# Optimization experiments

Hardware: AMD Instinct MI355X
Metric: run time of the kernel (lower is better)

The kernel has to match this reference:

```python
"""Two layers of a hybrid diffusion / flow-matching backbone over latent tokens with an un-noised context prefix.

Each layer: adaLN-modulated sandwich-RMSNorm token-mixing sub-layer (parallel head groups: S5 complex-diagonal SSM |
FNet 2-D Fourier | 2-D neighbourhood attention, sharing ONE input projection and ONE output projection), then an
adaLN-modulated sandwich-RMSNorm SwiGLU FFN. Context tokens go through the same weights, modulated by c_ctx.

Inputs: x (BATCH, SEQ, D_MODEL), c (BATCH, D_MODEL), ctx (BATCH, CTX_LEN, D_MODEL), c_ctx (D_MODEL,), per-layer weights
stacked on a leading DEPTH axis. Output: latent stream (BATCH, SEQ, D_MODEL).
"""
import math
import jax, jax.numpy as jnp
from jax import lax
import numpy as np

D_MODEL = 1024
BATCH = 2
SEQ = 8192
DEPTH = 2

GRID_W = 64
CTX_LEN = 256
SSM_WIDTH = 3 * D_MODEL // 8
SSM_GROUP = 16
SSM_GROUPS = SSM_WIDTH // SSM_GROUP
SSM_STATE = 64
FNET_WIDTH = D_MODEL // 4
FNET_GROUPS = 4
FNET_GROUP = FNET_WIDTH // FNET_GROUPS
HEAD_DIM = 64
NA_WIDTH = 3 * D_MODEL // 8
NA_HEADS = NA_WIDTH // HEAD_DIM
IN_WIDTH = SSM_WIDTH + FNET_WIDTH + 3 * NA_WIDTH
NA_ROWS_MAX = 8
NA_COLS = 16
RPB_ROWS = 2 * NA_ROWS_MAX - 1
RPB_COLS = 2 * NA_COLS - 1
ROPE_BASE = 10000.0
D_FF = -(-8 * D_MODEL // (3 * 256)) * 256
EPS = 1e-6


def rmsnorm(x, g):
    x32 = x.astype(jnp.float32)
    y = x32 * lax.rsqrt(jnp.mean(x32 * x32, axis=-1, keepdims=True) + EPS)
    return (y * g.astype(jnp.float32)).astype(x.dtype)


def modulate(x, shift, scale):
    return x * (1 + scale) + shift


def axial_rope(x, row, col):
    half = HEAD_DIM // 2
    quarter = half // 2
    freqs = ROPE_BASE ** (-jnp.arange(quarter, dtype=jnp.float32) / quarter)

    def rot(xs, pos):
        ang = pos.astype(jnp.float32)[:, None] * freqs
        cos = jnp.cos(ang)[None, :, None, :]
        sin = jnp.sin(ang)[None, :, None, :]
        x1, x2 = xs[..., :quarter], xs[..., quarter:]
        return jnp.concatenate([x1 * cos - x2 * sin, x2 * cos + x1 * sin], axis=-1)

    x32 = x.astype(jnp.float32)
    return jnp.concatenate([rot(x32[..., :half], row), rot(x32[..., half:], col)], axis=-1).astype(x.dtype)


def ssm_discretise(a_re, a_im, log_dt, b_re, b_im):
    lam = lax.complex(a_re.astype(jnp.float32), a_im.astype(jnp.float32))
    dt = jnp.exp(log_dt.astype(jnp.float32))[:, None]
    lam_bar = jnp.exp(lam * dt)
    bmat = lax.complex(b_re.astype(jnp.float32), b_im.astype(jnp.float32))
    b_bar = ((lam_bar - 1) / lam)[..., None] * bmat
    return lam_bar, b_bar


def ssm_scan(lam_bar, bu, h0, reverse):
    if h0 is not None:
        edge = -1 if reverse else 0
        bu = bu.at[:, edge].add(lam_bar * h0)
    a = jnp.broadcast_to(lam_bar, bu.shape)

    def combine(e1, e2):
        a1, b1 = e1
        a2, b2 = e2
        return a1 * a2, a2 * b1 + b2

    _, h = lax.associative_scan(combine, (a, bu), axis=1, reverse=reverse)
    return h


def s5_mixer(u, uc, a_re, a_im, log_dt, b_re, b_im, c_re, c_im, d_skip, w_glu, need_ctx_out):
    B, L, _ = u.shape
    Lc = uc.shape[1]
    u32 = u.astype(jnp.float32)
    uc32 = uc.astype(jnp.float32)
    ug = u32.reshape(B, L, SSM_GROUPS, SSM_GROUP).astype(jnp.complex64)
    ucg = uc32.reshape(B, Lc, SSM_GROUPS, SSM_GROUP).astype(jnp.complex64)
    dsk = d_skip.astype(jnp.float32)
    y = u32 * dsk
    yc = uc32 * dsk if need_ctx_out else None
    for direction in range(2):
        rev = direction == 1
        lam_bar, b_bar = ssm_discretise(a_re[direction], a_im[direction], log_dt[direction],
                                        b_re[direction], b_im[direction])
        cmat = lax.complex(c_re[direction].astype(jnp.float32), c_im[direction].astype(jnp.float32))
        hc = ssm_scan(lam_bar, jnp.einsum('gph,blgh->blgp', b_bar, ucg), None, rev)
        h0 = hc[:, 0] if rev else hc[:, -1]
        h = ssm_scan(lam_bar, jnp.einsum('gph,blgh->blgp', b_bar, ug), h0, rev)
        y = y + jnp.einsum('ghp,blgp->blgh', cmat, h).real.reshape(B, L, SSM_WIDTH)
        if need_ctx_out:
            yc = yc + jnp.einsum('ghp,blgp->blgh', cmat, hc).real.reshape(B, Lc, SSM_WIDTH)

    def glu(z):
        z = jax.nn.gelu(z).astype(u.dtype)
        return z * jax.nn.sigmoid(z @ w_glu)

    return glu(y), (glu(yc) if need_ctx_out else None)


def fnet_mixer(f, w_fourier):
    B, L, _ = f.shape
    fg = f.astype(jnp.float32).reshape(B, L, FNET_GROUPS, FNET_GROUP)
    mixed = jnp.fft.fft2(fg, axes=(1, 3), norm="ortho").real.reshape(B, L, FNET_WIDTH)
    return mixed.astype(f.dtype) @ w_fourier


def na_latent(q, k, v, kc, vc, rpb):
    B, L, H, d = q.shape
    R = L // GRID_W
    wr = min(NA_ROWS_MAX, R)
    nwin = wr * NA_COLS
    qg = q.reshape(B, R, GRID_W, H, d)
    kg = k.reshape(B, R, GRID_W, H, d)
    vg = v.reshape(B, R, GRID_W, H, d)
    cols = jnp.arange(GRID_W)
    col_start = jnp.clip(cols - NA_COLS // 2, 0, GRID_W - NA_COLS)
    col_idx = col_start[:, None] + jnp.arange(NA_COLS)
    dc = col_idx - cols[:, None] + (NA_COLS - 1)
    scale = d ** -0.5

    def row_block(args):
        r, q_row = args
        rs = jnp.clip(r - wr // 2, 0, R - wr)
        k_rows = lax.dynamic_slice_in_dim(kg, rs, wr, axis=1)
        v_rows = lax.dynamic_slice_in_dim(vg, rs, wr, axis=1)
        k_win = k_rows[:, :, col_idx]
        v_win = v_rows[:, :, col_idx]
        dr = rs + jnp.arange(wr) - r + (NA_ROWS_MAX - 1)
        bias = rpb[:, dr[:, None, None], dc[None]]
        bias = jnp.transpose(bias, (0, 2, 1, 3)).astype(jnp.float32)
        s_win = jnp.einsum('bqhd,bwqkhd->bhqwk', q_row, k_win).astype(jnp.float32) * scale + bias[None]
        s_win = s_win.reshape(B, H, GRID_W, nwin)
        s_ctx = jnp.einsum('bqhd,bchd->bhqc', q_row, kc).astype(jnp.float32) * scale
        p = jax.nn.softmax(jnp.concatenate([s_win, s_ctx], axis=-1), axis=-1).astype(q.dtype)
        p_win = p[..., :nwin].reshape(B, H, GRID_W, wr, NA_COLS)
        p_ctx = p[..., nwin:]
        return (jnp.einsum('bhqwk,bwqkhd->bqhd', p_win, v_win)
                + jnp.einsum('bhqc,bchd->bqhd', p_ctx, vc))

    o = lax.map(row_block, (jnp.arange(R), jnp.moveaxis(qg, 1, 0)))
    return jnp.moveaxis(o, 0, 1).reshape(B, L, H * d)


def na_context(qc, kc, vc):
    B, Lc, H, d = qc.shape
    s = jnp.einsum('bqhd,bkhd->bhqk', qc, kc).astype(jnp.float32) * d ** -0.5
    p = jax.nn.softmax(s, axis=-1).astype(qc.dtype)
    return jnp.einsum('bhqk,bkhd->bqhd', p, vc).reshape(B, Lc, H * d)


def swiglu(h, w_gate, w_up, w_down):
    return (jax.nn.silu(h @ w_gate) * (h @ w_up)) @ w_down


def trunk_layer(x, xc, c, c_ctx, row, col, w_mod, b_mod, g_pre_mix, g_post_mix, w_in,
                ssm_a_re, ssm_a_im, ssm_log_dt, ssm_b_re, ssm_b_im, ssm_c_re, ssm_c_im, ssm_d, w_glu,
                w_fourier, na_rpb, w_out, g_pre_ffn, g_post_ffn, w_ffn_gate, w_ffn_up, w_ffn_down, last):
    B, L, _ = x.shape
    Lc = xc.shape[1]
    mod = (jax.nn.silu(c) @ w_mod + b_mod)[:, None, :]
    mod_c = jax.nn.silu(c_ctx) @ w_mod + b_mod
    sh1, sc1, g1, sh2, sc2, g2 = jnp.split(mod, 6, axis=-1)
    sh1c, sc1c, g1c, sh2c, sc2c, g2c = jnp.split(mod_c, 6, axis=-1)

    h = modulate(rmsnorm(x, g_pre_mix), sh1, sc1) @ w_in
    hc = modulate(rmsnorm(xc, g_pre_mix), sh1c, sc1c) @ w_in
    splits = list(np.cumsum([SSM_WIDTH, FNET_WIDTH, NA_WIDTH, NA_WIDTH]))
    u, f, q, k, v = jnp.split(h, splits, axis=-1)
    uc, fc, qc, kc, vc = jnp.split(hc, splits, axis=-1)

    y_ssm, yc_ssm = s5_mixer(u, uc, ssm_a_re, ssm_a_im, ssm_log_dt, ssm_b_re, ssm_b_im,
                             ssm_c_re, ssm_c_im, ssm_d, w_glu, not last)
    y_fft = fnet_mixer(f, w_fourier)
    q = axial_rope(q.reshape(B, L, NA_HEADS, HEAD_DIM), row, col)
    k = axial_rope(k.reshape(B, L, NA_HEADS, HEAD_DIM), row, col)
    v = v.reshape(B, L, NA_HEADS, HEAD_DIM)
    kc = kc.reshape(B, Lc, NA_HEADS, HEAD_DIM)
    vc = vc.reshape(B, Lc, NA_HEADS, HEAD_DIM)
    y_na = na_latent(q, k, v, kc, vc, na_rpb)
    o = jnp.concatenate([y_ssm, y_fft, y_na], axis=-1) @ w_out
    x = x + g1 * rmsnorm(o, g_post_mix)
    if not last:
        y_fft_c = fnet_mixer(fc, w_fourier)
        y_na_c = na_context(qc.reshape(B, Lc, NA_HEADS, HEAD_DIM), kc, vc)
        oc = jnp.concatenate([yc_ssm, y_fft_c, y_na_c], axis=-1) @ w_out
        xc = xc + g1c * rmsnorm(oc, g_post_mix)

    x = x + g2 * rmsnorm(swiglu(modulate(rmsnorm(x, g_pre_ffn), sh2, sc2), w_ffn_gate, w_ffn_up, w_ffn_down), g_post_ffn)
    if not last:
        xc = xc + g2c * rmsnorm(swiglu(modulate(rmsnorm(xc, g_pre_ffn), sh2c, sc2c), w_ffn_gate, w_ffn_up, w_ffn_down), g_post_ffn)
    else:
        xc = None
    return x, xc


def setup_inputs(seed: int = 0) -> dict:
    key = jax.random.key(seed)
    ks = jax.random.split(key, 26)
    f32 = jnp.float32

    def nrm(k, shape, scale):
        return jax.random.normal(k, shape, f32) * scale

    G, P, Hc = SSM_GROUPS, SSM_STATE, SSM_GROUP
    n_idx = jnp.arange(P, dtype=f32)
    return {
        "x": nrm(ks[0], (BATCH, SEQ, D_MODEL), 1.0),
        "c": nrm(ks[1], (BATCH, D_MODEL), 1.0),
        "ctx": nrm(ks[2], (BATCH, CTX_LEN, D_MODEL), 1.0),
        "c_ctx": nrm(ks[3], (D_MODEL,), 1.0),
        "w_mod": nrm(ks[4], (DEPTH, D_MODEL, 6 * D_MODEL), D_MODEL ** -0.5),
        "b_mod": nrm(ks[5], (DEPTH, 6 * D_MODEL), 0.01),
        "g_pre_mix": 1.0 + nrm(ks[6], (DEPTH, D_MODEL), 0.1),
        "g_post_mix": 1.0 + nrm(ks[7], (DEPTH, D_MODEL), 0.1),
        "w_in": nrm(ks[8], (DEPTH, D_MODEL, IN_WIDTH), D_MODEL ** -0.5),
        "ssm_a_re": -0.5 + nrm(ks[9], (DEPTH, 2, G, P), 0.01),
        "ssm_a_im": math.pi * n_idx + nrm(ks[10], (DEPTH, 2, G, P), 0.01),
        "ssm_log_dt": jax.random.uniform(ks[11], (DEPTH, 2, G), f32, math.log(1e-3), math.log(1e-1)),
        "ssm_b_re": nrm(ks[12], (DEPTH, 2, G, P, Hc), (2 * Hc) ** -0.5),
        "ssm_b_im": nrm(ks[13], (DEPTH, 2, G, P, Hc), (2 * Hc) ** -0.5),
        "ssm_c_re": nrm(ks[14], (DEPTH, 2, G, Hc, P), (2 * P) ** -0.5),
        "ssm_c_im": nrm(ks[15], (DEPTH, 2, G, Hc, P), (2 * P) ** -0.5),
        "ssm_d": nrm(ks[16], (DEPTH, SSM_WIDTH), 1.0),
        "w_glu": nrm(ks[17], (DEPTH, SSM_WIDTH, SSM_WIDTH), SSM_WIDTH ** -0.5),
        "w_fourier": nrm(ks[18], (DEPTH, FNET_WIDTH, FNET_WIDTH), FNET_WIDTH ** -0.5),
        "na_rpb": nrm(ks[19], (DEPTH, NA_HEADS, RPB_ROWS, RPB_COLS), 0.02),
        "w_out": nrm(ks[20], (DEPTH, D_MODEL, D_MODEL), D_MODEL ** -0.5),
        "g_pre_ffn": 1.0 + nrm(ks[21], (DEPTH, D_MODEL), 0.1),
        "g_post_ffn": 1.0 + nrm(ks[22], (DEPTH, D_MODEL), 0.1),
        "w_ffn_gate": nrm(ks[23], (DEPTH, D_MODEL, D_FF), D_MODEL ** -0.5),
        "w_ffn_up": nrm(ks[24], (DEPTH, D_MODEL, D_FF), D_MODEL ** -0.5),
        "w_ffn_down": nrm(ks[25], (DEPTH, D_FF, D_MODEL), D_FF ** -0.5),
    }


def reference(x, c, ctx, c_ctx, w_mod, b_mod, g_pre_mix, g_post_mix, w_in,
              ssm_a_re, ssm_a_im, ssm_log_dt, ssm_b_re, ssm_b_im, ssm_c_re, ssm_c_im, ssm_d, w_glu,
              w_fourier, na_rpb, w_out, g_pre_ffn, g_post_ffn, w_ffn_gate, w_ffn_up, w_ffn_down):
    L = x.shape[1]
    t = jnp.arange(L)
    row = t // GRID_W
    col = t % GRID_W
    xc = ctx
    for layer in range(DEPTH):
        x, xc = trunk_layer(
            x, xc, c, c_ctx, row, col, w_mod[layer], b_mod[layer], g_pre_mix[layer], g_post_mix[layer], w_in[layer],
            ssm_a_re[layer], ssm_a_im[layer], ssm_log_dt[layer], ssm_b_re[layer], ssm_b_im[layer],
            ssm_c_re[layer], ssm_c_im[layer], ssm_d[layer], w_glu[layer], w_fourier[layer], na_rpb[layer],
            w_out[layer], g_pre_ffn[layer], g_post_ffn[layer], w_ffn_gate[layer], w_ffn_up[layer], w_ffn_down[layer],
            last=(layer == DEPTH - 1))
    return x
```

## Files before the change

### kernel.hip

```cpp
#include <hip/hip_runtime.h>
#include <hip/hip_bf16.h>
#include <hip/hip_cooperative_groups.h>
#include <cstdio>
#include <cstdint>
namespace cg = cooperative_groups;

#ifndef MK_MULTI
#define MK_MULTI 0
#endif

typedef __attribute__((ext_vector_type(8))) short bf16x8;
typedef __attribute__((ext_vector_type(4))) float f32x4;
typedef __attribute__((ext_vector_type(16))) float f32x16;
typedef unsigned short u16;

#define DEV __device__ __forceinline__

constexpr int DM = 1024, SEQ = 8192, LCX = 256;
constexpr int NLAT = 2 * SEQ, NCTX = 2 * LCX, MR = NLAT + NCTX;
constexpr int INW = 1792, DFF = 2816;
constexpr int TCH = 32, NCH = MR / TCH;
constexpr int NPH = 22;
constexpr float EPS = 1e-6f;

struct Params {
  const float *x, *c, *ctx, *c_ctx, *w_mod, *b_mod, *g_pre_mix, *g_post_mix, *w_in;
  const float *a_re, *a_im, *log_dt, *b_re, *b_im, *c_re, *c_im, *ssm_d, *w_glu, *w_fourier, *rpb, *w_out;
  const float *g_pre_ffn, *g_post_ffn, *w_gate, *w_up, *w_down;
  float* out;
  u16 *wt_in, *wt_out, *wt_glu, *wt_gu, *wt_dn, *A_out, *A_end, *D128, *D256, *Tmat, *MWt;
  float *lamT, *mod, *xctx, *E, *Ktau;
  u16 *abuf, *UB, *fbuf, *qbuf, *kbuf, *vT, *vTc, *zbuf, *A1, *Gbuf, *ycat, *obuf, *hidden;
};

DEV int g_tid() { int t = threadIdx.x; asm volatile("" : "+v"(t)); return t; }
DEV u16 f2bf(float f) { unsigned u = __float_as_uint(f); u += 0x7fffu + ((u >> 16) & 1u); return (u16)(u >> 16); }
DEV float bf2f(u16 h) { return __uint_as_float(((unsigned)h) << 16); }
DEV unsigned pack2(float a, float b) { return (unsigned)f2bf(a) | ((unsigned)f2bf(b) << 16); }
DEV void store_bf4(u16* p, float a, float b, float c, float d) { uint2 v; v.x = pack2(a, b); v.y = pack2(c, d); *(uint2*)p = v; }
DEV float wave_sum(float v) {
#pragma unroll
  for (int o = 32; o >= 1; o >>= 1) v += __shfl_xor(v, o);
  return v;
}
DEV float hw_sin_rev(float r) { return __builtin_amdgcn_sinf(r); }
DEV float hw_cos_rev(float r) { return __builtin_amdgcn_cosf(r); }

template <int BMODE, class Epi>
DEV void gemm_tile(const u16* A, int lda, const u16* B, int ldb, int K, int n0, int m0, int mmax, char* smem,
                   const Epi& epi) {
  const int tid = g_tid(), lane = tid & 63, w = tid >> 6;
  const int wn = w & 1, wm = w >> 1;
  f32x16 acc[2][2];
#pragma unroll
  for (int i = 0; i < 2; ++i)
#pragma unroll
    for (int j = 0; j < 2; ++j)
#pragma unroll
      for (int r = 0; r < 16; ++r) acc[i][j][r] = 0.f;
  uint4 ra[4], rb[4];
  auto gload = [&](int k0) {
#pragma unroll
    for (int i = 0; i < 4; ++i) {
      int id = tid + 256 * i;
      int r = id >> 3, ch = id & 7;
      ra[i] = *(const uint4*)(A + (size_t)(n0 + r) * lda + k0 + ch * 8);
      if (BMODE == 0) {
        int m = m0 + r;
        m = m < mmax ? m : mmax - 1;
        rb[i] = *(const uint4*)(B + (size_t)m * ldb + k0 + ch * 8);
      } else if (BMODE == 2) {
        int k = k0 + ch * 8;
        rb[i] = *(const uint4*)(B + ((size_t)(k >> 4) * MR + (m0 + r)) * 16 + (k & 15));
      } else {
        int kk = id >> 4, nch = id & 15;
        rb[i] = *(const uint4*)(B + (size_t)(k0 + kk) * ldb + m0 + nch * 8);
      }
    }
  };
  auto sstore = [&](int buf) {
    char* sa = smem + buf * 32768;
    char* sb = sa + 16384;
#pragma unroll
    for (int i = 0; i < 4; ++i) {
      int id = tid + 256 * i;
      int r = id >> 3, ch = id & 7;
      *(uint4*)(sa + r * 128 + ((ch ^ (r & 7)) << 4)) = ra[i];
      if (BMODE != 1) {
        *(uint4*)(sb + r * 128 + ((ch ^ (r & 7)) << 4)) = rb[i];
      } else {
        int kk = id >> 4, nch = id & 15;
#pragma unroll
        for (int e = 0; e < 8; ++e) {
          unsigned wd = (e >> 1) == 0 ? rb[i].x : (e >> 1) == 1 ? rb[i].y : (e >> 1) == 2 ? rb[i].z : rb[i].w;
          u16 v = (u16)((e & 1) ? (wd >> 16) : (wd & 0xffffu));
          int n = nch * 8 + e;
          *(u16*)(sb + n * 128 + ((((kk >> 3) ^ (n & 7)) << 4) + (kk & 7) * 2)) = v;
        }
      }
    }
  };
  const int nk = K >> 6;
  gload(0);
  sstore(0);
  __syncthreads();
  for (int kt = 0; kt < nk; ++kt) {
    if (kt + 1 < nk) gload((kt + 1) << 6);
    const char* sa = smem + (kt & 1) * 32768;
    const char* sb = sa + 16384;
#pragma unroll
    for (int ks = 0; ks < 4; ++ks) {
      bf16x8 af[2], bfr[2];
      const int ch = ks * 2 + (lane >> 5);
#pragma unroll
      for (int i = 0; i < 2; ++i) {
        int row = wn * 64 + i * 32 + (lane & 31);
        af[i] = *(const bf16x8*)(sa + row * 128 + ((ch ^ (row & 7)) << 4));
      }
#pragma unroll
      for (int j = 0; j < 2; ++j) {
        int row = wm * 64 + j * 32 + (lane & 31);
        bfr[j] = *(const bf16x8*)(sb + row * 128 + ((ch ^ (row & 7)) << 4));
      }
#pragma unroll
      for (int i = 0; i < 2; ++i)
#pragma unroll
        for (int j = 0; j < 2; ++j)
          acc[i][j] = __builtin_amdgcn_mfma_f32_32x32x16_bf16(af[i], bfr[j], acc[i][j], 0, 0, 0);
    }
    if (kt + 1 < nk) sstore((kt + 1) & 1);
    __syncthreads();
  }
  epi(acc, n0 + wn * 64, m0 + wm * 64, lane);
}

template <class F>
DEV void for_quads(f32x16 (&acc)[2][2], int nW, int mW, int lane, F f) {
#pragma unroll
  for (int i = 0; i < 2; ++i)
#pragma unroll
    for (int j = 0; j < 2; ++j)
#pragma unroll
      for (int q = 0; q < 4; ++q) {
        int nf = nW + i * 32 + 8 * q + 4 * (lane >> 5);
        int m = mW + j * 32 + (lane & 31);
        f(nf, m, acc[i][j][4 * q], acc[i][j][4 * q + 1], acc[i][j][4 * q + 2], acc[i][j][4 * q + 3]);
      }
}

struct EpiInproj {
  const Params& P;
  DEV void operator()(f32x16 (&acc)[2][2], int nW, int mW, int lane) const {
    const int hi = lane >> 5;
#pragma unroll
    for (int i = 0; i < 2; ++i) {
      const int nt = nW + i * 32;
#pragma unroll
      for (int j = 0; j < 2; ++j) {
        const int m = mW + j * 32 + (lane & 31);
        f32x16 a = acc[i][j];
        if (nt < 384) {
#pragma unroll
          for (int q = 0; q < 4; ++q) {
            int nf = nt + 8 * q + 4 * hi;
            int g = nf >> 4, h = nf & 15;
            u16* dst = P.UB + ((size_t)(g * NCH + (m >> 5))) * 768 + (m & 31) * 16 + h;
            store_bf4(dst, a[4 * q], a[4 * q + 1], a[4 * q + 2], a[4 * q + 3]);
          }
        } else if (nt < 640) {
#pragma unroll
          for (int q = 0; q < 4; ++q) {
            int nf = nt + 8 * q + 4 * hi - 384;
            store_bf4(P.fbuf + (size_t)m * 256 + nf, a[4 * q], a[4 * q + 1], a[4 * q + 2], a[4 * q + 3]);
          }
        } else if (nt < 1408) {
          const bool isq = nt < 1024;
          const int off = nt - (isq ? 640 : 1024);
          if (m < NLAT) {
            const int l = m & (SEQ - 1);
            const float pos = (off & 32) ? (float)(l & 63) : (float)(l >> 6);
#pragma unroll
            for (int e = 0; e < 8; ++e) {
              int fl = 8 * (e >> 2) + 4 * hi + (e & 3);
              float freq = exp2f(-(float)fl * (13.287712379549449f / 16.f));
              float rev = pos * freq * 0.15915494309189535f;
              float sn = hw_sin_rev(rev), cs = hw_cos_rev(rev);
              float x1 = a[e], x2 = a[e + 8];
              a[e] = x1 * cs - x2 * sn;
              a[e + 8] = x2 * cs + x1 * sn;
            }
          }
          const float sc = isq ? 0.125f : 1.f;
          u16* base = (isq ? P.qbuf : P.kbuf) + (size_t)m * 384 + off;
#pragma unroll
          for (int q = 0; q < 4; ++q)
            store_bf4(base + 8 * q + 4 * hi, a[4 * q] * sc, a[4 * q + 1] * sc, a[4 * q + 2] * sc, a[4 * q + 3] * sc);
        } else {
#pragma unroll
          for (int r = 0; r < 16; ++r) {
            int feat = nt - 1408 + (r & 3) + 8 * (r >> 2) + 4 * hi;
            if (m < NLAT)
              P.vT[((size_t)((m >> 13) * 384 + feat)) * SEQ + (m & (SEQ - 1))] = f2bf(a[r]);
            else
              P.vTc[((size_t)(((m - NLAT) >> 8) * 384 + feat)) * LCX + ((m - NLAT) & 255)] = f2bf(a[r]);
          }
        }
      }
    }
  }
};

struct EpiSsmEnd {
  float* Eg;
  DEV void operator()(f32x16 (&acc)[2][2], int nW, int mW, int lane) const {
    for_quads(acc, nW, mW, lane, [&](int nf, int m, float a, float b, float c, float d) {
      if (m < NCH) *(float4*)(Eg + (size_t)m * 256 + nf) = make_float4(a, b, c, d);
    });
  }
};

DEV float gelu_tanh(float x) {
  float u = 0.7978845608028654f * (x + 0.044715f * x * x * x);
  float t = 1.f - 2.f / (1.f + __expf(2.f * u));
  return 0.5f * x * (1.f + t);
}

struct EpiSsmOut {
  u16* zb;
  int g;
  DEV void operator()(f32x16 (&acc)[2][2], int nW, int mW, int lane) const {
    for_quads(acc, nW, mW, lane, [&](int nf, int m, float a, float b, float c, float d) {
      if (m < NCH) {
        int t = nf >> 4, h = nf & 15;
        store_bf4(zb + ((size_t)g * MR + m * TCH + t) * 16 + h, gelu_tanh(a), gelu_tanh(b), gelu_tanh(c),
                  gelu_tanh(d));
      }
    });
  }
};

struct EpiGlu {
  const u16* zb;
  u16* yc;
  DEV void operator()(f32x16 (&acc)[2][2], int nW, int mW, int lane) const {
    for_quads(acc, nW, mW, lane, [&](int nf, int m, float a, float b, float c, float d) {
      uint2 zz = *(const uint2*)(zb + ((size_t)(nf >> 4) * MR + m) * 16 + (nf & 15));
      float z0 = bf2f((u16)(zz.x & 0xffff)), z1 = bf2f((u16)(zz.x >> 16));
      float z2 = bf2f((u16)(zz.y & 0xffff)), z3 = bf2f((u16)(zz.y >> 16));
      store_bf4(yc + (size_t)m * 1024 + nf, z0 / (1.f + __expf(-a)), z1 / (1.f + __expf(-b)), z2 / (1.f + __expf(-c)),
                z3 / (1.f + __expf(-d)));
    });
  }
};

struct EpiFnetA {
  u16* A1b;
  DEV void operator()(f32x16 (&acc)[2][2], int nW, int mW, int lane) const {
    for_quads(acc, nW, mW, lane, [&](int nf, int m, float a, float b, float c, float d) {
      int k1 = nf >> 1;
      int cc = m >> 8, j = m & 255;
      u16* p = A1b + ((size_t)(k1 * 128 + cc * 2)) * 256 + j;
      p[0] = f2bf(a);
      p[256] = f2bf(b);
      p[128 * 256] = f2bf(c);
      p[128 * 256 + 256] = f2bf(d);
    });
  }
};

struct EpiFnetCtx {
  u16* Gb;
  DEV void operator()(f32x16 (&acc)[2][2], int nW, int mW, int lane) const {
    for_quads(acc, nW, mW, lane, [&](int nf, int m, float a, float b, float c, float d) {
      int k = nf >> 1;
      const float s = 1.f / 128.f;
      u16* p = Gb + (size_t)k * 512 + m;
      p[0] = f2bf(a * s);
      p[256] = f2bf(b * s);
      p[512] = f2bf(c * s);
      p[512 + 256] = f2bf(d * s);
    });
  }
};

struct EpiFnetC {
  u16* Gb;
  DEV void operator()(f32x16 (&acc)[2][2], int nW, int mW, int lane) const {
    for_quads(acc, nW, mW, lane, [&](int nf, int m, float a, float b, float c, float d) {
      int k2 = nf >> 1;
      const float s = 0.0013810679320049757f;
      u16* p = Gb + (size_t)k2 * 128 * 512 + m;
      p[0] = f2bf(a * s);
      p[256] = f2bf(b * s);
      p[128 * 512] = f2bf(c * s);
      p[128 * 512 + 256] = f2bf(d * s);
    });
  }
};

struct EpiStoreBf {
  u16* dst;
  int ld, coff;
  DEV void operator()(f32x16 (&acc)[2][2], int nW, int mW, int lane) const {
    for_quads(acc, nW, mW, lane, [&](int nf, int m, float a, float b, float c, float d) {
      store_bf4(dst + (size_t)m * ld + coff + nf, a, b, c, d);
    });
  }
};

struct EpiGateUp {
  u16* hid;
  DEV void operator()(f32x16 (&acc)[2][2], int nW, int mW, int lane) const {
    const int hi = lane >> 5;
#pragma unroll
    for (int j = 0; j < 2; ++j) {
      const int m = mW + j * 32 + (lane & 31);
#pragma unroll
      for (int q = 0; q < 4; ++q) {
        float o[4];
#pragma unroll
        for (int e = 0; e < 4; ++e) {
          float g = acc[0][j][4 * q + e], u = acc[1][j][4 * q + e];
          o[e] = g / (1.f + __expf(-g)) * u;
        }
        int col = (nW >> 6) * 32 + 8 * q + 4 * hi;
        store_bf4(hid + (size_t)m * DFF + col, o[0], o[1], o[2], o[3]);
      }
    }
  }
};

DEV void transpose_tile(const float* src, int K, int N, u16* dst, int mode, int kt, int nt, char* smem) {
  float* s = (float*)smem;
  const int tid = g_tid();
  const int k0 = kt * 64, n0 = nt * 64;
#pragma unroll
  for (int i = 0; i < 4; ++i) {
    int id = tid + 256 * i;
    int kk = id >> 4, c4 = id & 15;
    float4 v = *(const float4*)(src + (size_t)(k0 + kk) * N + n0 + c4 * 4);
    s[kk * 65 + c4 * 4 + 0] = v.x;
    s[kk * 65 + c4 * 4 + 1] = v.y;
    s[kk * 65 + c4 * 4 + 2] = v.z;
    s[kk * 65 + c4 * 4 + 3] = v.w;
  }
  __syncthreads();
#pragma unroll
  for (int i = 0; i < 2; ++i) {
    int id = tid + 256 * i;
    int nn = id >> 3, kc = id & 7;
    int n = n0 + nn;
    int row = mode == 0 ? n : (64 * (n >> 5) + (n & 31) + (mode == 2 ? 32 : 0));
    uint4 o;
    o.x = pack2(s[(kc * 8 + 0) * 65 + nn], s[(kc * 8 + 1) * 65 + nn]);
    o.y = pack2(s[(kc * 8 + 2) * 65 + nn], s[(kc * 8 + 3) * 65 + nn]);
    o.z = pack2(s[(kc * 8 + 4) * 65 + nn], s[(kc * 8 + 5) * 65 + nn]);
    o.w = pack2(s[(kc * 8 + 6) * 65 + nn], s[(kc * 8 + 7) * 65 + nn]);
    *(uint4*)(dst + (size_t)row * K + k0 + kc * 8) = o;
  }
  __syncthreads();
}

DEV void lam_pow(float are, float aim, float dt, int n, float& pr, float& pi) {
  float mag = expf((float)n * are * dt);
  double rev = (double)n * (double)aim * (double)dt * 0.15915494309189535;
  rev -= rint(rev);
  float fr = (float)rev;
  pr = mag * hw_cos_rev(fr);
  pi = mag * hw_sin_rev(fr);
}
DEV void zoh_factor(float are, float aim, float dt, float& fr, float& fi) {
  float lr, li;
  lam_pow(are, aim, dt, 1, lr, li);
  float nr = lr - 1.f, ni = li;
  float d2 = are * are + aim * aim;
  fr = (nr * are + ni * aim) / d2;
  fi = (ni * are - nr * aim) / d2;
}

constexpr int PREP_TR = 2852;
constexpr int PREP_KF = 24 * 63;
constexpr int PREP_WC = 24 * 2 * 32;
constexpr int PREP_WE = 24 * 2 * 8;
constexpr int PREP_MW = 64;
constexpr int PREP_N = PREP_TR + PREP_KF + PREP_WC + PREP_WE + PREP_MW;
constexpr int EXPAND_N = 24 * 32;

DEV void prep_job(const Params& P, int layer, int job, char* smem) {
  const int tid = g_tid();
  if (job < PREP_TR) {
    int j = job;
    if (j < 448) { transpose_tile(P.w_in + (size_t)layer * DM * INW, DM, INW, P.wt_in, 0, j / 28, j % 28, smem); return; }
    j -= 448;
    if (j < 256) { transpose_tile(P.w_out + (size_t)layer * DM * DM, DM, DM, P.wt_out, 0, j / 16, j % 16, smem); return; }
    j -= 256;
    if (j < 36) { transpose_tile(P.w_glu + (size_t)layer * 384 * 384, 384, 384, P.wt_glu, 0, j / 6, j % 6, smem); return; }
    j -= 36;
    if (j < 704) { transpose_tile(P.w_gate + (size_t)layer * DM * DFF, DM, DFF, P.wt_gu, 1, j / 44, j % 44, smem); return; }
    j -= 704;
    if (j < 704) { transpose_tile(P.w_up + (size_t)layer * DM * DFF, DM, DFF, P.wt_gu, 2, j / 44, j % 44, smem); return; }
    j -= 704;
    transpose_tile(P.w_down + (size_t)layer * DFF * DM, DFF, DM, P.wt_dn, 0, j / 16, j % 16, smem);
    return;
  }
  job -= PREP_TR;
  float* sf = (float*)smem;
  if (job < PREP_KF) {
    const int g = job / 63, delta = job % 63 - 31;
    const int ad = delta < 0 ? -delta : delta;
    float* sQ = sf;
    float* sCQ = sf + 256;
    if (tid < 128) {
      int dir = tid >> 6, p = tid & 63;
      int ix = ((layer * 2 + dir) * 24 + g) * 64 + p;
      float are = P.a_re[ix], aim = P.a_im[ix], dt = expf(P.log_dt[(layer * 2 + dir) * 24 + g]);
      float pr, pi, fr, fi;
      lam_pow(are, aim, dt, ad, pr, pi);
      zoh_factor(are, aim, dt, fr, fi);
      sQ[(dir * 64 + p) * 2 + 0] = pr * fr - pi * fi;
      sQ[(dir * 64 + p) * 2 + 1] = pr * fi + pi * fr;
    }
    __syncthreads();
#pragma unroll
    for (int i = 0; i < 8; ++i) {
      int e = tid + 256 * i;
      int dir = e >> 10, h = (e >> 6) & 15, p = e & 63;
      size_t ci = ((size_t)(((layer * 2 + dir) * 24 + g) * 16 + h)) * 64 + p;
      float cr = P.c_re[ci], cim = P.c_im[ci];
      float qr = sQ[(dir * 64 + p) * 2], qi = sQ[(dir * 64 + p) * 2 + 1];
      sCQ[e * 2 + 0] = cr * qr - cim * qi;
      sCQ[e * 2 + 1] = cr * qi + cim * qr;
    }
    __syncthreads();
    const int h = tid >> 4, hp = tid & 15;
    float val = 0.f;
#pragma unroll
    for (int dir = 0; dir < 2; ++dir) {
      bool need = dir == 0 ? (delta >= 0) : (delta <= 0);
      if (need) {
        const float* br = P.b_re + ((size_t)(((layer * 2 + dir) * 24 + g) * 64)) * 16 + hp;
        const float* bi = P.b_im + ((size_t)(((layer * 2 + dir) * 24 + g) * 64)) * 16 + hp;
        const float* cq = sCQ + ((dir * 16 + h) * 64) * 2;
        for (int p = 0; p < 64; ++p) val += cq[p * 2] * br[p * 16] - cq[p * 2 + 1] * bi[p * 16];
      }
    }
    if (delta == 0 && h == hp) val += P.ssm_d[layer * 384 + g * 16 + h];
    P.Ktau[(size_t)job * 256 + tid] = val;
    __syncthreads();
    return;
  }
  job -= PREP_KF;
  if (job < PREP_WC) {
    const int j = job & 31, dir = (job >> 5) & 1, g = job >> 6;
    float* sP = sf;
    if (tid < 64) {
      int p = tid;
      int ix = ((layer * 2 + dir) * 24 + g) * 64 + p;
      float are = P.a_re[ix], aim = P.a_im[ix], dt = expf(P.log_dt[(layer * 2 + dir) * 24 + g]);
      float pr, pi;
      lam_pow(are, aim, dt, dir == 0 ? j + 1 : 32 - j, pr, pi);
      sP[p * 2] = pr;
      sP[p * 2 + 1] = pi;
      if (j == 0) {
        float tr, ti;
        lam_pow(are, aim, dt, 32, tr, ti);
        P.lamT[((dir * 24 + g) * 64 + p) * 2] = tr;
        P.lamT[((dir * 24 + g) * 64 + p) * 2 + 1] = ti;
      }
    }
    __syncthreads();
#pragma unroll
    for (int i = 0; i < 8; ++i) {
      int e = tid + 256 * i;
      int h = e >> 7, pc = e & 127, p = pc >> 1, ri = pc & 1;
      size_t ci = ((size_t)(((layer * 2 + dir) * 24 + g) * 16 + h)) * 64 + p;
      float cr = P.c_re[ci], cim = P.c_im[ci];
      float pr = sP[p * 2], pi = sP[p * 2 + 1];
      float v = ri == 0 ? (cr * pr - cim * pi) : -(cr * pi + cim * pr);
      P.A_out[((size_t)(g * 512 + j * 16 + h)) * 768 + 512 + dir * 128 + pc] = f2bf(v);
    }
    __syncthreads();
    return;
  }
  job -= PREP_WC;
  if (job < PREP_WE) {
    const int jq = job & 7, dir = (job >> 3) & 1, g = job >> 4;
    float* sP = sf;
    {
      int jj = tid >> 6, p = tid & 63;
      int j = jq * 4 + jj;
      int ix = ((layer * 2 + dir) * 24 + g) * 64 + p;
      float are = P.a_re[ix], aim = P.a_im[ix], dt = expf(P.log_dt[(layer * 2 + dir) * 24 + g]);
      float pr, pi, fr, fi;
      lam_pow(are, aim, dt, dir == 0 ? 31 - j : j, pr, pi);
      zoh_factor(are, aim, dt, fr, fi);
      sP[(jj * 64 + p) * 2] = pr * fr - pi * fi;
      sP[(jj * 64 + p) * 2 + 1] = pr * fi + pi * fr;
    }
    __syncthreads();
    {
      const int prow = tid >> 1, half = tid & 1, p = prow >> 1, ri = prow & 1;
      const size_t bbase = ((size_t)(((layer * 2 + dir) * 24 + g) * 64 + p)) * 16;
      u16* dst = P.A_end + ((size_t)(g * 256 + dir * 128 + prow)) * 512 + jq * 64 + half * 32;
#pragma unroll
      for (int q = 0; q < 2; ++q) {
        int jj = half * 2 + q;
        float pr = sP[(jj * 64 + p) * 2], pi = sP[(jj * 64 + p) * 2 + 1];
        unsigned pk[8];
#pragma unroll
        for (int h2 = 0; h2 < 8; ++h2) {
          float b0r = P.b_re[bbase + 2 * h2], b0i = P.b_im[bbase + 2 * h2];
          float b1r = P.b_re[bbase + 2 * h2 + 1], b1i = P.b_im[bbase + 2 * h2 + 1];
          float v0 = ri == 0 ? (pr * b0r - pi * b0i) : (pr * b0i + pi * b0r);
          float v1 = ri == 0 ? (pr * b1r - pi * b1i) : (pr * b1i + pi * b1r);
          pk[h2] = pack2(v0, v1);
        }
        *(uint4*)(dst + q * 16) = make_uint4(pk[0], pk[1], pk[2], pk[3]);
        *(uint4*)(dst + q * 16 + 8) = make_uint4(pk[4], pk[5], pk[6], pk[7]);
      }
    }
    __syncthreads();
    return;
  }
  job -= PREP_WE;
  {
    const int nb = job & 7, g = (job >> 3) & 3, ri = job >> 5;
    const float* wf = P.w_fourier + (size_t)layer * 256 * 256;
    const int n = nb * 32 + (tid >> 3), jg = tid & 7;
    unsigned pk[4];
#pragma unroll
    for (int jp = 0; jp < 4; ++jp) {
      float sum2[2];
#pragma unroll
      for (int q = 0; q < 2; ++q) {
        int j = jg * 8 + jp * 2 + q;
        float sum = 0.f;
        for (int m = 0; m < 64; ++m) {
          float fr = (float)((m * j) & 63) * (1.f / 64.f);
          float tr = ri ? hw_sin_rev(fr) : hw_cos_rev(fr);
          sum += tr * wf[(size_t)(g * 64 + m) * 256 + n];
        }
        sum2[q] = sum;
      }
      pk[jp] = pack2(sum2[0], sum2[1]);
    }
    *(uint4*)(P.MWt + (size_t)n * 512 + ri * 256 + g * 64 + jg * 8) = make_uint4(pk[0], pk[1], pk[2], pk[3]);
  }
}

DEV void expand_job(const Params& P, int job) {
  const int tid = g_tid();
  const int g = job >> 5, t = job & 31;
  const int h = tid >> 4, cgp = tid & 15;
  u16* dst = P.A_out + ((size_t)(g * 512 + t * 16 + h)) * 768 + cgp * 32;
#pragma unroll
  for (int q = 0; q < 2; ++q) {
    int sidx = cgp * 2 + q;
    int dI = t - sidx + 31;
    const float4* src = (const float4*)(P.Ktau + ((size_t)(g * 63 + dI)) * 256 + h * 16);
    float4 a = src[0], b = src[1], c = src[2], d = src[3];
    *(uint4*)(dst + q * 16) = make_uint4(pack2(a.x, a.y), pack2(a.z, a.w), pack2(b.x, b.y), pack2(b.z, b.w));
    *(uint4*)(dst + q * 16 + 8) = make_uint4(pack2(c.x, c.y), pack2(c.z, c.w), pack2(d.x, d.y), pack2(d.z, d.w));
  }
}

constexpr int CONST_MOD = 384, CONST_D128 = 16, CONST_D256 = 64, CONST_T = 1024;
constexpr int CONST_N = CONST_MOD + CONST_D128 + CONST_D256 + CONST_T;

DEV void const_job(const Params& P, int job, char* smem) {
  const int tid = g_tid();
  if (job < CONST_MOD) {
    const int layer = job / 192, cb = job % 192;
    float* sv = (float*)smem;
    float* red = sv + 3 * 1024;
    for (int i = tid; i < 3 * 1024; i += 256) {
      int v = i >> 10, k = i & 1023;
      float cv = v < 2 ? P.c[v * 1024 + k] : P.c_ctx[k];
      sv[i] = cv / (1.f + __expf(-cv));
    }
    __syncthreads();
    const int kg = tid >> 5, cl = tid & 31;
    const int n = cb * 32 + cl;
    const float* W = P.w_mod + (size_t)layer * DM * 6144 + n;
    float a0 = 0.f, a1 = 0.f, a2 = 0.f;
#pragma unroll 8
    for (int k = kg * 128; k < kg * 128 + 128; ++k) {
      float wv = W[(size_t)k * 6144];
      a0 += sv[k] * wv;
      a1 += sv[1024 + k] * wv;
      a2 += sv[2048 + k] * wv;
    }
    red[(kg * 3 + 0) * 32 + cl] = a0;
    red[(kg * 3 + 1) * 32 + cl] = a1;
    red[(kg * 3 + 2) * 32 + cl] = a2;
    __syncthreads();
    if (tid < 96) {
      int v = tid >> 5, c2 = tid & 31;
      float s = P.b_mod[layer * 6144 + cb * 32 + c2];
      for (int q = 0; q < 8; ++q) s += red[(q * 3 + v) * 32 + c2];
      P.mod[(layer * 3 + v) * 6144 + cb * 32 + c2] = s;
    }
    __syncthreads();
    return;
  }
  job -= CONST_MOD;
  if (job < CONST_D128) {
#pragma unroll
    for (int i = 0; i < 8; ++i) {
      int idx = job * 2048 + tid + 256 * i;
      int row = idx >> 7, r = idx & 127;
      int k1 = row >> 1, ri = row & 1;
      float fr = (float)((k1 * r) & 127) * (1.f / 128.f);
      P.D128[idx] = f2bf(ri ? -hw_sin_rev(fr) : hw_cos_rev(fr));
    }
    return;
  }
  job -= CONST_D128;
  if (job < CONST_D256) {
#pragma unroll
    for (int i = 0; i < 8; ++i) {
      int idx = job * 2048 + tid + 256 * i;
      int row = idx >> 8, l = idx & 255;
      int k = row >> 1, ri = row & 1;
      float fr = (float)((k * l) & 255) * (1.f / 256.f);
      P.D256[idx] = f2bf(ri ? -hw_sin_rev(fr) : hw_cos_rev(fr));
    }
    return;
  }
  job -= CONST_D256;
  {
#pragma unroll
    for (int i = 0; i < 8; ++i) {
      int idx = job * 2048 + tid + 256 * i;
      int k1 = idx >> 14, row = (idx >> 7) & 127, col = idx & 127;
      int k2 = row >> 1, ri = row & 1, cc = col >> 1, rj = col & 1;
      float fr = (float)((cc * (k1 + 128 * k2)) & 8191) * (1.f / 8192.f);
      float cs = hw_cos_rev(fr), sn = hw_sin_rev(fr);
      float v = (ri == rj) ? cs : (ri == 0 ? sn : -sn);
      P.Tmat[idx] = f2bf(v);
    }
  }
}

DEV float4 ld4(const float* p) { return *(const float4*)p; }
DEV float4 ldbf4(const u16* p) {
  uint2 v = *(const uint2*)p;
  return make_float4(bf2f((u16)(v.x & 0xffff)), bf2f((u16)(v.x >> 16)), bf2f((u16)(v.y & 0xffff)), bf2f((u16)(v.y >> 16)));
}
DEV float sq4(float4 v) { return v.x * v.x + v.y * v.y + v.z * v.z + v.w * v.w; }

DEV void rowop(const Params& P, int kind, int layer, int m, int lane) {
  const bool last = layer == 1;
  if (kind == 2 && last && m >= NLAT) return;
  const int mi = m < NLAT ? (m >> 13) : 2;
  float* resid = m < NLAT ? P.out + (size_t)m * DM : P.xctx + (size_t)(m - NLAT) * DM;
  const float* xin;
  if (kind == 0 || (kind == 1 && layer == 0))
    xin = m < NLAT ? P.x + (size_t)m * DM : P.ctx + (size_t)(m - NLAT) * DM;
  else
    xin = resid;
  const float* modv = P.mod + (size_t)(layer * 3 + mi) * 6144;
  float4 v[4];
#pragma unroll
  for (int i = 0; i < 4; ++i) v[i] = ld4(xin + i * 256 + lane * 4);
  if (kind != 0) {
    const float* gpost = (kind == 1 ? P.g_post_mix : P.g_post_ffn) + layer * DM;
    const float* gate = modv + (kind == 1 ? 2048 : 5120);
    float4 o[4];
    float ss = 0.f;
#pragma unroll
    for (int i = 0; i < 4; ++i) {
      o[i] = ldbf4(P.obuf + (size_t)m * DM + i * 256 + lane * 4);
      ss += sq4(o[i]);
    }
    ss = wave_sum(ss);
    float rinv = rsqrtf(ss * (1.f / DM) + EPS);
#pragma unroll
    for (int i = 0; i < 4; ++i) {
      float4 gp = ld4(gpost + i * 256 + lane * 4), gt = ld4(gate + i * 256 + lane * 4);
      v[i].x += gt.x * (o[i].x * rinv * gp.x);
      v[i].y += gt.y * (o[i].y * rinv * gp.y);
      v[i].z += gt.z * (o[i].z * rinv * gp.z);
      v[i].w += gt.w * (o[i].w * rinv * gp.w);
    }
    if (kind == 2 && last) {
#pragma unroll
      for (int i = 0; i < 4; ++i) *(float4*)(P.out + (size_t)m * DM + i * 256 + lane * 4) = v[i];
      return;
    }
#pragma unroll
    for (int i = 0; i < 4; ++i) *(float4*)(resid + i * 256 + lane * 4) = v[i];
  }
  const int la = kind == 2 ? layer + 1 : layer;
  const float* gpre = (kind == 1 ? P.g_pre_ffn : P.g_pre_mix) + la * DM;
  const float* mv = P.mod + (size_t)(la * 3 + mi) * 6144;
  const float* sh = mv + (kind == 1 ? 3072 : 0);
  const float* sc = mv + (kind == 1 ? 4096 : 1024);
  float ss = 0.f;
#pragma unroll
  for (int i = 0; i < 4; ++i) ss += sq4(v[i]);
  ss = wave_sum(ss);
  float rinv = rsqrtf(ss * (1.f / DM) + EPS);
#pragma unroll
  for (int i = 0; i < 4; ++i) {
    int col = i * 256 + lane * 4;
    float4 gp = ld4(gpre + col), s1 = ld4(sc + col), s0 = ld4(sh + col);
    store_bf4(P.abuf + (size_t)m * DM + col, v[i].x * rinv * gp.x * (1.f + s1.x) + s0.x,
              v[i].y * rinv * gp.y * (1.f + s1.y) + s0.y, v[i].z * rinv * gp.z * (1.f + s1.z) + s0.z,
              v[i].w * rinv * gp.w * (1.f + s1.w) + s0.w);
  }
}

DEV void attn_wave(const Params& P, int layer, bool isctx, int b, int h, int r, int cgp, int lane) {
  const int qi = lane & 15, g = lane >> 4;
  int mq, c = 0, cs = 0, cb = 0, rs = 0;
  if (!isctx) {
    c = cgp * 16 + qi;
    mq = b * SEQ + r * 64 + c;
    cs = c - 8;
    cs = cs < 0 ? 0 : (cs > 48 ? 48 : cs);
    cb = cgp == 0 ? 0 : (cgp == 1 ? 8 : (cgp == 2 ? 24 : 32));
    rs = r - 4;
    rs = rs < 0 ? 0 : (rs > 120 ? 120 : rs);
  } else {
    mq = NLAT + b * LCX + cgp * 16 + qi;
  }
  const u16* qp = P.qbuf + (size_t)mq * 384 + h * 64 + g * 8;
  const bf16x8 qf0 = *(const bf16x8*)qp, qf1 = *(const bf16x8*)(qp + 32);
  f32x4 o[4];
#pragma unroll
  for (int d = 0; d < 4; ++d) o[d] = f32x4{0.f, 0.f, 0.f, 0.f};
  float mrun = -1e30f, lrun = 0.f;
  const float* rp = P.rpb + (size_t)(layer * 6 + h) * 465;
  const int nblk = isctx ? 8 : 16;
  for (int kb = 0; kb < nblk; ++kb) {
    const bool win = (!isctx) && kb < 8;
    size_t krow0;
    const u16* vbase;
    int vld;
    if (win) {
      int tok0 = (rs + kb) * 64 + cb;
      krow0 = (size_t)b * SEQ + tok0;
      vbase = P.vT + ((size_t)(b * 384 + h * 64)) * SEQ + tok0;
      vld = SEQ;
    } else {
      int kc = (isctx ? kb : kb - 8) * 32;
      krow0 = (size_t)NLAT + b * LCX + kc;
      vbase = P.vTc + ((size_t)(b * 384 + h * 64)) * LCX + kc;
      vld = LCX;
    }
    f32x4 s[2];
#pragma unroll
    for (int t = 0; t < 2; ++t) {
      const u16* kp = P.kbuf + (krow0 + t * 16 + qi) * 384 + h * 64 + g * 8;
      bf16x8 k0 = *(const bf16x8*)kp, k1 = *(const bf16x8*)(kp + 32);
      f32x4 z = {0.f, 0.f, 0.f, 0.f};
      z = __builtin_amdgcn_mfma_f32_16x16x32_bf16(k0, qf0, z, 0, 0, 0);
      s[t] = __builtin_amdgcn_mfma_f32_16x16x32_bf16(k1, qf1, z, 0, 0, 0);
    }
    if (win) {
      const int dr = rs + kb - r + 7;
#pragma unroll
      for (int t = 0; t < 2; ++t)
#pragma unroll
        for (int i = 0; i < 4; ++i) {
          int keycol = cb + t * 16 + g * 4 + i;
          bool valid = keycol >= cs && keycol < cs + 16;
          int dc = keycol - c + 15;
          dc = dc < 0 ? 0 : (dc > 30 ? 30 : dc);
          float bias = rp[dr * 31 + dc];
          s[t][i] = valid ? s[t][i] + bias : -1e30f;
        }
    }
    float mx = fmaxf(fmaxf(fmaxf(s[0][0], s[0][1]), fmaxf(s[0][2], s[0][3])),
                     fmaxf(fmaxf(s[1][0], s[1][1]), fmaxf(s[1][2], s[1][3])));
    mx = fmaxf(mx, __shfl_xor(mx, 16));
    mx = fmaxf(mx, __shfl_xor(mx, 32));
    const float mnew = fmaxf(mrun, mx);
    const float alpha = __expf(mrun - mnew);
    mrun = mnew;
    float p[8], psum = 0.f;
#pragma unroll
    for (int t = 0; t < 2; ++t)
#pragma unroll
      for (int i = 0; i < 4; ++i) {
        p[t * 4 + i] = __expf(s[t][i] - mnew);
        psum += p[t * 4 + i];
      }
    lrun = lrun * alpha + psum;
    bf16x8 pf;
#pragma unroll
    for (int e = 0; e < 8; ++e) pf[e] = (short)f2bf(p[e]);
#pragma unroll
    for (int d = 0; d < 4; ++d) {
      o[d] *= alpha;
      const u16* vp = vbase + (size_t)(d * 16 + qi) * vld + g * 4;
      uint2 v0 = *(const uint2*)vp, v1 = *(const uint2*)(vp + 16);
      union { uint4 u; bf16x8 v; } cv;
      cv.u = make_uint4(v0.x, v0.y, v1.x, v1.y);
      o[d] = __builtin_amdgcn_mfma_f32_16x16x32_bf16(cv.v, pf, o[d], 0, 0, 0);
    }
  }
  float l = lrun + __shfl_xor(lrun, 16);
  l += __shfl_xor(l, 32);
  const float inv = 1.f / l;
#pragma unroll
  for (int d = 0; d < 4; ++d)
    store_bf4(P.ycat + (size_t)mq * DM + 640 + h * 64 + d * 16 + g * 4, o[d][0] * inv, o[d][1] * inv, o[d][2] * inv,
              o[d][3] * inv);
}

DEV void carry_wave(const Params& P, int wjob, int lane) {
  const int pg = wjob & 7;
  int combo = wjob >> 3;
  const int g = combo % 24;
  combo /= 24;
  const int dir = combo & 1, b = combo >> 1;
  const int p = pg * 8 + (lane & 7), seg = lane >> 3;
  const float lr = P.lamT[((dir * 24 + g) * 64 + p) * 2], li = P.lamT[((dir * 24 + g) * 64 + p) * 2 + 1];
  auto chunk_of = [&](int n) {
    if (n < 8) return 512 + b * 8 + (dir ? 7 - n : n);
    int c = n - 8;
    return b * 256 + (dir ? 255 - c : c);
  };
  float2 e[33];
  float cr = 0.f, ci = 0.f;
#pragma unroll
  for (int i = 0; i < 33; ++i) {
    size_t row = (size_t)(g * NCH + chunk_of(seg * 33 + i));
    e[i] = *(const float2*)(P.E + row * 256 + dir * 128 + p * 2);
  }
#pragma unroll
  for (int i = 0; i < 33; ++i) {
    float nr = lr * cr - li * ci + e[i].x, ni = lr * ci + li * cr + e[i].y;
    cr = nr;
    ci = ni;
  }
  float sr = lr, si = li;
#pragma unroll
  for (int k = 0; k < 5; ++k) {
    float t = sr * sr - si * si;
    si = 2.f * sr * si;
    sr = t;
  }
  const float l33r = sr * lr - si * li, l33i = sr * li + si * lr;
  float stR = 0.f, stI = 0.f;
#pragma unroll
  for (int k = 1; k < 8; ++k) {
    int src = (lane - 8) & 63;
    float pr_ = __shfl(stR, src), pi_ = __shfl(stI, src), er = __shfl(cr, src), ei = __shfl(ci, src);
    if (seg == k) {
      stR = l33r * pr_ - l33i * pi_ + er;
      stI = l33r * pi_ + l33i * pr_ + ei;
    }
  }
  cr = stR;
  ci = stI;
#pragma unroll
  for (int i = 0; i < 33; ++i) {
    size_t row = (size_t)(g * NCH + chunk_of(seg * 33 + i));
    *(unsigned*)(P.UB + row * 768 + 512 + dir * 128 + p * 2) = pack2(cr, ci);
    float nr = lr * cr - li * ci + e[i].x, ni = lr * ci + li * cr + e[i].y;
    cr = nr;
    ci = ni;
  }
}

DEV void run_phase(const Params& P, int ph, int bid, int nblk, char* smem) {
  const int lane = g_tid() & 63, w = g_tid() >> 6;
  if (ph == 0) {
    for (int job = bid; job < CONST_N + PREP_N; job += nblk) {
      if (job < CONST_N) const_job(P, job, smem);
      else prep_job(P, 0, job - CONST_N, smem);
    }
    return;
  }
  if (ph == 1) {
    for (int job = bid; job < MR / 4 + EXPAND_N; job += nblk) {
      if (job < MR / 4) rowop(P, 0, 0, job * 4 + w, lane);
      else expand_job(P, job - MR / 4);
    }
    return;
  }
  const int layer = (ph - 2) / 10, sub = (ph - 2) % 10;
  switch (sub) {
    case 0: {
      EpiInproj epi{P};
      const int nexp = layer == 1 ? EXPAND_N : 0;
      for (int job = bid; job < 14 * 132 + nexp; job += nblk) {
        if (job >= 14 * 132) { expand_job(P, job - 14 * 132); continue; }
        int mt = job / 14, nt = job % 14;
        gemm_tile<0>(P.wt_in, DM, P.abuf, DM, DM, nt * 128, mt * 128, MR, smem, epi);
      }
    } break;
    case 1: {
      const int J0 = 1536, J1 = J0 + 48, J2 = J1 + 240, J3 = J2 + 512, J4 = J3 + 16;
      for (int job = bid; job < J4; job += nblk) {
        if (job < J0) {
          int r = job & 127, bh = job >> 7;
          attn_wave(P, layer, false, bh / 6, bh % 6, r, w, lane);
        } else if (job < J1) {
          int j = job - J0;
          int qb = j & 3, bh = j >> 2;
          attn_wave(P, layer, true, bh / 6, bh % 6, 0, qb * 4 + w, lane);
        } else if (job < J2) {
          int j = job - J1;
          int g = j / 10, t = j % 10;
          EpiSsmEnd epi{P.E + (size_t)g * NCH * 256};
          gemm_tile<0>(P.A_end + (size_t)g * 256 * 512, 512, P.UB + (size_t)g * NCH * 768, 768, 512, (t & 1) * 128,
                           (t >> 1) * 128, NCH, smem, epi);
        } else if (job < J3) {
          int j = job - J2;
          int b = j >> 8, t = j & 255;
          EpiFnetA epi{P.A1 + (size_t)b * 128 * 128 * 256};
          gemm_tile<1>(P.D128, 128, P.fbuf + (size_t)b * SEQ * 256, 64 * 256, 128, (t & 1) * 128, (t >> 1) * 128,
                          64 * 256, smem, epi);
        } else {
          int j = job - J3;
          int b = j >> 3, t = j & 7;
          EpiFnetCtx epi{P.Gbuf + (size_t)(NLAT + b * LCX) * 512};
          gemm_tile<1>(P.D256, 256, P.fbuf + (size_t)(NLAT + b * LCX) * 256, 256, 256, (t & 3) * 128, (t >> 2) * 128,
                          256, smem, epi);
        }
      }
    } break;
    case 2: {
      for (int job = bid; job < 192; job += nblk) carry_wave(P, job * 4 + w, lane);
    } break;
    case 3: {
      for (int job = bid; job < 480 + 512; job += nblk) {
        if (job < 480) {
          int g = job / 20, t = job % 20;
          EpiSsmOut epi{P.zbuf, g};
          gemm_tile<0>(P.A_out + (size_t)g * 512 * 768, 768, P.UB + (size_t)g * NCH * 768, 768, 768, (t & 3) * 128,
                       (t >> 2) * 128, NCH, smem, epi);
        } else {
          int j = job - 480;
          int bk = j >> 1, t = j & 1;
          int k1 = bk & 127, b = bk >> 7;
          EpiFnetC epi{P.Gbuf + (size_t)(b * SEQ + k1) * 512};
          gemm_tile<1>(P.Tmat + (size_t)k1 * 128 * 128, 128, P.A1 + (size_t)bk * 128 * 256, 256, 128, 0, t * 128, 256,
                       smem, epi);
        }
      }
    } break;
    case 4: {
      for (int job = bid; job < 396 + 264; job += nblk) {
        if (job < 396) {
          EpiGlu epi{P.zbuf, P.ycat};
          gemm_tile<2>(P.wt_glu, 384, P.zbuf, 384, 384, (job % 3) * 128, (job / 3) * 128, MR, smem, epi);
        } else {
          int j = job - 396;
          EpiStoreBf epi{P.ycat, DM, 384};
          gemm_tile<0>(P.MWt, 512, P.Gbuf, 512, 512, (j & 1) * 128, (j >> 1) * 128, MR, smem, epi);
        }
      }
    } break;
    case 5: {
      EpiStoreBf epi{P.obuf, DM, 0};
      for (int job = bid; job < 8 * 132; job += nblk)
        gemm_tile<0>(P.wt_out, DM, P.ycat, DM, DM, (job & 7) * 128, (job >> 3) * 128, MR, smem, epi);
    } break;
    case 6: {
      for (int job = bid; job < MR / 4; job += nblk) rowop(P, 1, layer, job * 4 + w, lane);
    } break;
    case 7: {
      EpiGateUp epi{P.hidden};
      for (int job = bid; job < 44 * 132; job += nblk)
        gemm_tile<0>(P.wt_gu, DM, P.abuf, DM, DM, (job % 44) * 128, (job / 44) * 128, MR, smem, epi);
    } break;
    case 8: {
      EpiStoreBf epi{P.obuf, DM, 0};
      for (int job = bid; job < 8 * 132; job += nblk)
        gemm_tile<0>(P.wt_dn, DFF, P.hidden, DFF, DFF, (job & 7) * 128, (job >> 3) * 128, MR, smem, epi);
    } break;
    case 9: {
      const int nrow = MR / 4;
      const int total = nrow + (layer == 0 ? PREP_N : 0);
      for (int job = bid; job < total; job += nblk) {
        if (job < nrow) rowop(P, 2, layer, job * 4 + w, lane);
        else prep_job(P, 1, job - nrow, smem);
      }
    } break;
  }
}

#if MK_MULTI
__global__ void __launch_bounds__(256, 2) phase_kernel(Params P, int ph) {
  __shared__ __attribute__((aligned(16))) char smem[65536];
  run_phase(P, ph, blockIdx.x, gridDim.x, smem);
}
#else
#define XB_XCNT(j) (64 * (j))
#define XB_XSUB(j) (1024 + 64 * (j))
#define XB_XGEN(j) (2048 + 64 * (j))
#define XB_TOP 3072
#define XB_TOPGEN 3136
#define XB_WORDS 3200
DEV unsigned xb_ld(unsigned* p) { return __hip_atomic_load(p, __ATOMIC_RELAXED, __HIP_MEMORY_SCOPE_AGENT); }
DEV unsigned xb_add(unsigned* p, unsigned v) { return __hip_atomic_fetch_add(p, v, __ATOMIC_RELAXED, __HIP_MEMORY_SCOPE_AGENT); }

DEV void grid_barrier(unsigned* bar, unsigned k, unsigned xcc, unsigned nloc, unsigned nx) {
  asm volatile("s_waitcnt vmcnt(0)" ::: "memory");
  __syncthreads();
  if (threadIdx.x == 0) {
    const unsigned old = xb_add(&bar[XB_XSUB(xcc)], 1u);
    if (old + 1u == k * nloc) {
      __builtin_amdgcn_fence(__ATOMIC_RELEASE, "agent");
      asm volatile("s_waitcnt vmcnt(0)" ::: "memory");
      const unsigned og = xb_add(&bar[XB_TOP], 1u);
      if (og + 1u == k * nx) xb_add(&bar[XB_TOPGEN], 1u);
      else
        while (xb_ld(&bar[XB_TOPGEN]) < k) __builtin_amdgcn_s_sleep(4);
      __builtin_amdgcn_fence(__ATOMIC_ACQUIRE, "agent");
      xb_add(&bar[XB_XGEN(xcc)], 1u);
      asm volatile("s_waitcnt vmcnt(0)" ::: "memory");
    } else {
      while (xb_ld(&bar[XB_XGEN(xcc)]) < k) __builtin_amdgcn_s_sleep(8);
      __builtin_amdgcn_fence(__ATOMIC_ACQUIRE, "agent");
      asm volatile("s_waitcnt vmcnt(0)" ::: "memory");
    }
  }
  __syncthreads();
}

__global__ void __launch_bounds__(256) fwd_megakernel(Params P, unsigned* bar) {
  __shared__ __attribute__((aligned(16))) char smem[65536];
  cg::grid_group grid = cg::this_grid();
  const unsigned xcc = (unsigned)__builtin_amdgcn_s_getreg((3 << 11) | 20) & 0xFu;
  if (threadIdx.x == 0) xb_add(&bar[XB_XCNT(xcc)], 1u);
  __threadfence();
  grid.sync();
  unsigned nloc = 0, nx = 0;
#pragma unroll
  for (unsigned j = 0; j < 16; ++j) {
    const unsigned c = xb_ld(&bar[XB_XCNT(j)]);
    nx += c > 0u ? 1u : 0u;
    nloc = j == xcc ? c : nloc;
  }
  nloc = __builtin_amdgcn_readfirstlane(nloc);
  nx = __builtin_amdgcn_readfirstlane(nx);
  for (int ph = 0; ph < NPH; ++ph) {
    int bid = blockIdx.x;
    asm volatile("" : "+s"(bid));
    run_phase(P, ph, bid, gridDim.x, smem);
    if (ph + 1 < NPH) grid_barrier(bar, (unsigned)(ph + 1), xcc, nloc, nx);
  }
}
#endif

extern "C" void kernel_launch(void* const* d_in, const int* in_sizes, int n_in, void* d_out, int out_size, void* d_ws,
                              size_t ws_size, hipStream_t stream) {
  Params p{};
  const float* const* in = (const float* const*)d_in;
  p.x = in[0]; p.c = in[1]; p.ctx = in[2]; p.c_ctx = in[3]; p.w_mod = in[4]; p.b_mod = in[5];
  p.g_pre_mix = in[6]; p.g_post_mix = in[7]; p.w_in = in[8]; p.a_re = in[9]; p.a_im = in[10]; p.log_dt = in[11];
  p.b_re = in[12]; p.b_im = in[13]; p.c_re = in[14]; p.c_im = in[15]; p.ssm_d = in[16]; p.w_glu = in[17];
  p.w_fourier = in[18]; p.rpb = in[19]; p.w_out = in[20]; p.g_pre_ffn = in[21]; p.g_post_ffn = in[22];
  p.w_gate = in[23]; p.w_up = in[24]; p.w_down = in[25];
  p.out = (float*)d_out;
  char* ws = (char*)d_ws;
  size_t off = 0;
  auto alloc = [&](size_t bytes) { char* r = ws + off; off += (bytes + 255) & ~(size_t)255; return r; };
  p.wt_in = (u16*)alloc((size_t)INW * DM * 2);
  p.wt_out = (u16*)alloc((size_t)DM * DM * 2);
  p.wt_glu = (u16*)alloc((size_t)384 * 384 * 2);
  p.wt_gu = (u16*)alloc((size_t)2 * DFF * DM * 2);
  p.wt_dn = (u16*)alloc((size_t)DM * DFF * 2);
  p.A_out = (u16*)alloc((size_t)24 * 512 * 768 * 2);
  p.A_end = (u16*)alloc((size_t)24 * 256 * 512 * 2);
  p.D128 = (u16*)alloc(256 * 128 * 2);
  p.D256 = (u16*)alloc(512 * 256 * 2);
  p.Tmat = (u16*)alloc((size_t)128 * 128 * 128 * 2);
  p.MWt = (u16*)alloc(256 * 512 * 2);
  p.lamT = (float*)alloc(2 * 24 * 64 * 2 * 4);
  p.Ktau = (float*)alloc((size_t)24 * 63 * 256 * 4);
  p.mod = (float*)alloc(2 * 3 * 6144 * 4);
  p.abuf = (u16*)alloc((size_t)MR * DM * 2);
  p.xctx = (float*)alloc((size_t)NCTX * DM * 4);
  unsigned* bar = (unsigned*)alloc(XB_WORDS * 4);
  char* R = ws + off;
  size_t roff = 0;
  auto ralloc = [&](size_t bytes) { char* r = R + roff; roff += (bytes + 255) & ~(size_t)255; return r; };
  p.ycat = (u16*)ralloc((size_t)MR * DM * 2);
  p.UB = (u16*)ralloc((size_t)24 * NCH * 768 * 2);
  p.fbuf = (u16*)ralloc((size_t)MR * 256 * 2);
  p.qbuf = (u16*)ralloc((size_t)MR * 384 * 2);
  p.kbuf = (u16*)ralloc((size_t)MR * 384 * 2);
  p.vT = (u16*)ralloc((size_t)2 * 384 * SEQ * 2);
  p.vTc = (u16*)ralloc((size_t)2 * 384 * LCX * 2);
  p.E = (float*)ralloc((size_t)24 * NCH * 256 * 4);
  p.A1 = (u16*)ralloc((size_t)2 * 128 * 128 * 256 * 2);
  p.Gbuf = (u16*)ralloc((size_t)MR * 512 * 2);
  p.zbuf = p.qbuf;
  p.hidden = (u16*)R;
  const size_t hid_bytes = (((size_t)MR * DFF * 2) + 255) & ~(size_t)255;
  p.obuf = (u16*)(R + hid_bytes);
  size_t rneed = hid_bytes + (size_t)MR * DM * 2;
  if (rneed > roff) roff = rneed;
  if (off + roff > ws_size) {
    fprintf(stderr, "workspace too small: need %zu have %zu\n", off + roff, ws_size);
    return;
  }
#if MK_MULTI
  for (int ph = 0; ph < NPH; ++ph) phase_kernel<<<dim3(1024), dim3(256), 0, stream>>>(p, ph);
#else
  static int grid_blocks = 0;
  if (!grid_blocks) {
    int dev = 0, cus = 0, per_cu = 0;
    hipGetDevice(&dev);
    hipDeviceGetAttribute(&cus, hipDeviceAttributeMultiprocessorCount, dev);
    hipOccupancyMaxActiveBlocksPerMultiprocessor(&per_cu, fwd_megakernel, 256, 0);
    if (per_cu > 2) per_cu = 2;
    grid_blocks = cus * per_cu;
  }
  hipMemsetAsync(bar, 0, XB_WORDS * 4, stream);
  void* args[] = {&p, &bar};
  hipError_t e = hipLaunchCooperativeKernel((void*)fwd_megakernel, dim3(grid_blocks), dim3(256), args, 0, stream);
  if (e != hipSuccess) fprintf(stderr, "cooperative launch failed: %s (grid %d)\n", hipGetErrorString(e), grid_blocks);
#endif
}
```

Before: 2.955 ms.

## Add large-tile GEMM path with register prefetch and XCD-aware scheduling

Adds a 256-wide GEMM routine that prefetches global tiles into registers, double-buffers LDS and issues inline-asm ds_read_b128 with explicit waitcnt. The out-projection, gate/up and down GEMMs move to it, with jobs grouped per XCD so blocks on one XCD share operand tiles in cache. Workspace pointers become compile-time offsets from a single base pointer, which shrinks the kernel argument struct. Row ops now handle several rows per wave, and a probe hook that reruns phases under a compile flag is included. The wider tiles use more accumulator registers and can lower occupancy.

```diff
diff --git a/kernel.hip b/kernel.hip
--- a/kernel.hip
+++ b/kernel.hip
@@ -16,6 +16,7 @@
 
 #define DEV __device__ __forceinline__
 
+
 constexpr int DM = 1024, SEQ = 8192, LCX = 256;
 constexpr int NLAT = 2 * SEQ, NCTX = 2 * LCX, MR = NLAT + NCTX;
 constexpr int INW = 1792, DFF = 2816;
@@ -23,14 +24,77 @@
 constexpr int NPH = 22;
 constexpr float EPS = 1e-6f;
 
+constexpr size_t al256(size_t x) { return (x + 255) & ~(size_t)255; }
+constexpr size_t O_wt_in = 0;
+constexpr size_t O_wt_out = O_wt_in + al256((size_t)INW * DM * 2);
+constexpr size_t O_wt_glu = O_wt_out + al256((size_t)DM * DM * 2);
+constexpr size_t O_wt_gu = O_wt_glu + al256((size_t)384 * 384 * 2);
+constexpr size_t O_wt_dn = O_wt_gu + al256((size_t)2 * DFF * DM * 2);
+constexpr size_t O_A_out = O_wt_dn + al256((size_t)DM * DFF * 2);
+constexpr size_t O_A_end = O_A_out + al256((size_t)24 * 512 * 768 * 2);
+constexpr size_t O_D128 = O_A_end + al256((size_t)24 * 256 * 512 * 2);
+constexpr size_t O_D256 = O_D128 + al256(256 * 128 * 2);
+constexpr size_t O_Tmat = O_D256 + al256(512 * 256 * 2);
+constexpr size_t O_MWt = O_Tmat + al256((size_t)128 * 128 * 128 * 2);
+constexpr size_t O_lamT = O_MWt + al256(256 * 512 * 2);
+constexpr size_t O_Ktau = O_lamT + al256(2 * 24 * 64 * 2 * 4);
+constexpr size_t O_mod = O_Ktau + al256((size_t)24 * 63 * 256 * 4);
+constexpr size_t O_abuf = O_mod + al256(2 * 3 * 6144 * 4);
+constexpr size_t O_xctx = O_abuf + al256((size_t)MR * DM * 2);
+constexpr size_t O_bar = O_xctx + al256((size_t)NCTX * DM * 4);
+constexpr size_t O_R = O_bar + al256(16384);
+constexpr size_t O_ycat = O_R;
+constexpr size_t O_UB = O_ycat + al256((size_t)MR * DM * 2);
+constexpr size_t O_fbuf = O_UB + al256((size_t)24 * NCH * 768 * 2);
+constexpr size_t O_qbuf = O_fbuf + al256((size_t)MR * 256 * 2);
+constexpr size_t O_kbuf = O_qbuf + al256((size_t)MR * 384 * 2);
+constexpr size_t O_vT = O_kbuf + al256((size_t)MR * 384 * 2);
+constexpr size_t O_vTc = O_vT + al256((size_t)2 * 384 * SEQ * 2);
+constexpr size_t O_E = O_vTc + al256((size_t)2 * 384 * LCX * 2);
+constexpr size_t O_A1 = O_E + al256((size_t)24 * NCH * 256 * 4);
+constexpr size_t O_Gbuf = O_A1 + al256((size_t)2 * 128 * 128 * 256 * 2);
+constexpr size_t O_Rend = O_Gbuf + al256((size_t)MR * 512 * 2);
+constexpr size_t O_zbuf = O_qbuf;
+constexpr size_t O_hidden = O_R;
+constexpr size_t O_obuf = O_R + al256((size_t)MR * DFF * 2);
+constexpr size_t O_obuf_end = O_obuf + al256((size_t)MR * DM * 2);
+constexpr size_t WS_NEED = O_Rend > O_obuf_end ? O_Rend : O_obuf_end;
+
 struct Params {
   const float *x, *c, *ctx, *c_ctx, *w_mod, *b_mod, *g_pre_mix, *g_post_mix, *w_in;
   const float *a_re, *a_im, *log_dt, *b_re, *b_im, *c_re, *c_im, *ssm_d, *w_glu, *w_fourier, *rpb, *w_out;
   const float *g_pre_ffn, *g_post_ffn, *w_gate, *w_up, *w_down;
   float* out;
-  u16 *wt_in, *wt_out, *wt_glu, *wt_gu, *wt_dn, *A_out, *A_end, *D128, *D256, *Tmat, *MWt;
-  float *lamT, *mod, *xctx, *E, *Ktau;
-  u16 *abuf, *UB, *fbuf, *qbuf, *kbuf, *vT, *vTc, *zbuf, *A1, *Gbuf, *ycat, *obuf, *hidden;
+  char* ws;
+  DEV u16* wt_in() const { return (u16*)(ws + O_wt_in); }
+  DEV u16* wt_out() const { return (u16*)(ws + O_wt_out); }
+  DEV u16* wt_glu() const { return (u16*)(ws + O_wt_glu); }
+  DEV u16* wt_gu() const { return (u16*)(ws + O_wt_gu); }
+  DEV u16* wt_dn() const { return (u16*)(ws + O_wt_dn); }
+  DEV u16* A_out() const { return (u16*)(ws + O_A_out); }
+  DEV u16* A_end() const { return (u16*)(ws + O_A_end); }
+  DEV u16* D128() const { return (u16*)(ws + O_D128); }
+  DEV u16* D256() const { return (u16*)(ws + O_D256); }
+  DEV u16* Tmat() const { return (u16*)(ws + O_Tmat); }
+  DEV u16* MWt() const { return (u16*)(ws + O_MWt); }
+  DEV u16* abuf() const { return (u16*)(ws + O_abuf); }
+  DEV u16* UB() const { return (u16*)(ws + O_UB); }
+  DEV u16* fbuf() const { return (u16*)(ws + O_fbuf); }
+  DEV u16* qbuf() const { return (u16*)(ws + O_qbuf); }
+  DEV u16* kbuf() const { return (u16*)(ws + O_kbuf); }
+  DEV u16* vT() const { return (u16*)(ws + O_vT); }
+  DEV u16* vTc() const { return (u16*)(ws + O_vTc); }
+  DEV u16* zbuf() const { return (u16*)(ws + O_zbuf); }
+  DEV u16* A1() const { return (u16*)(ws + O_A1); }
+  DEV u16* Gbuf() const { return (u16*)(ws + O_Gbuf); }
+  DEV u16* ycat() const { return (u16*)(ws + O_ycat); }
+  DEV u16* obuf() const { return (u16*)(ws + O_obuf); }
+  DEV u16* hidden() const { return (u16*)(ws + O_hidden); }
+  DEV float* lamT() const { return (float*)(ws + O_lamT); }
+  DEV float* mod() const { return (float*)(ws + O_mod); }
+  DEV float* xctx() const { return (float*)(ws + O_xctx); }
+  DEV float* E() const { return (float*)(ws + O_E); }
+  DEV float* Ktau() const { return (float*)(ws + O_Ktau); }
 };
 
 DEV int g_tid() { int t = threadIdx.x; asm volatile("" : "+v"(t)); return t; }
@@ -134,12 +198,143 @@
   epi(acc, n0 + wn * 64, m0 + wm * 64, lane);
 }
 
-template <class F>
-DEV void for_quads(f32x16 (&acc)[2][2], int nW, int mW, int lane, F f) {
-#pragma unroll
-  for (int i = 0; i < 2; ++i)
-#pragma unroll
-    for (int j = 0; j < 2; ++j)
+typedef __attribute__((ext_vector_type(4))) unsigned u32x4;
+#define BIG_GLOAD(S, K0)                                                       \
+  S##a0 = *(const u32x4*)(ga + (K0));                                          \
+  S##a1 = *(const u32x4*)(ga + (size_t)64 * lda + (K0));                       \
+  S##a2 = *(const u32x4*)(ga + (size_t)128 * lda + (K0));                      \
+  S##a3 = *(const u32x4*)(ga + (size_t)192 * lda + (K0));                      \
+  S##b0 = *(const u32x4*)(gb + (K0));                                          \
+  S##b1 = *(const u32x4*)(gb + (size_t)64 * ldb + (K0));                       \
+  if (NJ >= 3) S##b2 = *(const u32x4*)(gb + (size_t)128 * ldb + (K0));         \
+  if (NJ == 4) S##b3 = *(const u32x4*)(gb + (size_t)192 * ldb + (K0));
+#define BIG_SSTORE(S, BUF)                                                     \
+  *(u32x4*)(smem + (BUF) * 32768 + soff) = S##a0;                              \
+  *(u32x4*)(smem + (BUF) * 32768 + soff + 4096) = S##a1;                       \
+  *(u32x4*)(smem + (BUF) * 32768 + soff + 8192) = S##a2;                       \
+  *(u32x4*)(smem + (BUF) * 32768 + soff + 12288) = S##a3;                      \
+  *(u32x4*)(smem + (BUF) * 32768 + 16384 + soff) = S##b0;                      \
+  *(u32x4*)(smem + (BUF) * 32768 + 16384 + soff + 4096) = S##b1;               \
+  if (NJ >= 3) *(u32x4*)(smem + (BUF) * 32768 + 16384 + soff + 8192) = S##b2;  \
+  if (NJ == 4) *(u32x4*)(smem + (BUF) * 32768 + 16384 + soff + 12288) = S##b3;
+template <int NJ, class Epi>
+DEV void gemm_big(const u16* A, int lda, const u16* B, int ldb, int K, int n0, int m0, char* smem, const Epi& epi) {
+  const int tid = g_tid(), lane = tid & 63, w = tid >> 6;
+  const int wn = w & 1, wm = w >> 1;
+  f32x16 acc[4][NJ];
+#pragma unroll
+  for (int i = 0; i < 4; ++i)
+#pragma unroll
+    for (int j = 0; j < NJ; ++j)
+#pragma unroll
+      for (int r = 0; r < 16; ++r) acc[i][j][r] = 0.f;
+  u32x4 pa0, pa1, pa2, pa3, pb0, pb1, pb2, pb3, qa0, qa1, qa2, qa3, qb0, qb1, qb2, qb3;
+  pb2 = pb3 = qb2 = qb3 = u32x4{0u, 0u, 0u, 0u};
+  const int lrow = tid >> 2, lch = tid & 3;
+  const u16* ga = A + (size_t)(n0 + lrow) * lda + lch * 8;
+  const u16* gb = B + (size_t)(m0 + lrow) * ldb + lch * 8;
+  const int soff = lrow * 64 + ((lch ^ ((lrow >> 2) & 3)) << 4);
+  const int frow = lane & 31, fhi = lane >> 5;
+  const int sw = (frow >> 2) & 3;
+  const unsigned lds0 = (unsigned)(uintptr_t)((__attribute__((address_space(3))) char*)smem);
+  const unsigned aA0 = lds0 + (wn * 128 + frow) * 64 + (((0 + fhi) ^ sw) << 4);
+  const unsigned aA1 = lds0 + (wn * 128 + frow) * 64 + (((2 + fhi) ^ sw) << 4);
+  const unsigned aB0 = lds0 + 16384 + (wm * 32 * NJ + frow) * 64 + (((0 + fhi) ^ sw) << 4);
+  const unsigned aB1 = lds0 + 16384 + (wm * 32 * NJ + frow) * 64 + (((2 + fhi) ^ sw) << 4);
+#define DSR(dst, addr, OFF) asm volatile("ds_read_b128 %0, %1 offset:%2" : "=v"(dst) : "v"(addr), "n"(OFF))
+#define BIG_LOADF(F, AA, AB, BUF)                                   \
+  DSR(F##a0, AA, (BUF) * 32768);                                     \
+  DSR(F##a1, AA, (BUF) * 32768 + 2048);                              \
+  DSR(F##a2, AA, (BUF) * 32768 + 4096);                              \
+  DSR(F##a3, AA, (BUF) * 32768 + 6144);                              \
+  DSR(F##b0, AB, (BUF) * 32768);                                     \
+  DSR(F##b1, AB, (BUF) * 32768 + 2048);                              \
+  if (NJ >= 3) DSR(F##b2, AB, (BUF) * 32768 + 4096);                 \
+  if (NJ == 4) DSR(F##b3, AB, (BUF) * 32768 + 6144);
+#define BIG_WAITF(N, F)                                                                                       \
+  asm volatile("s_waitcnt lgkmcnt(%8)"                                                                       \
+               : "+v"(F##a0), "+v"(F##a1), "+v"(F##a2), "+v"(F##a3), "+v"(F##b0), "+v"(F##b1), "+v"(F##b2), "+v"(F##b3) \
+               : "n"(N));
+#define BIG_MFMA(F)                                                                                           \
+  acc[0][0] = __builtin_amdgcn_mfma_f32_32x32x16_bf16(F##a0, F##b0, acc[0][0], 0, 0, 0);                        \
+  acc[0][1] = __builtin_amdgcn_mfma_f32_32x32x16_bf16(F##a0, F##b1, acc[0][1], 0, 0, 0);                        \
+  if (NJ >= 3) acc[0][NJ >= 3 ? 2 : 0] = __builtin_amdgcn_mfma_f32_32x32x16_bf16(F##a0, F##b2, acc[0][NJ >= 3 ? 2 : 0], 0, 0, 0); \
+  if (NJ == 4) acc[0][NJ - 1] = __builtin_amdgcn_mfma_f32_32x32x16_bf16(F##a0, F##b3, acc[0][NJ - 1], 0, 0, 0);  \
+  acc[1][0] = __builtin_amdgcn_mfma_f32_32x32x16_bf16(F##a1, F##b0, acc[1][0], 0, 0, 0);                        \
+  acc[1][1] = __builtin_amdgcn_mfma_f32_32x32x16_bf16(F##a1, F##b1, acc[1][1], 0, 0, 0);                        \
+  if (NJ >= 3) acc[1][NJ >= 3 ? 2 : 0] = __builtin_amdgcn_mfma_f32_32x32x16_bf16(F##a1, F##b2, acc[1][NJ >= 3 ? 2 : 0], 0, 0, 0); \
+  if (NJ == 4) acc[1][NJ - 1] = __builtin_amdgcn_mfma_f32_32x32x16_bf16(F##a1, F##b3, acc[1][NJ - 1], 0, 0, 0);  \
+  acc[2][0] = __builtin_amdgcn_mfma_f32_32x32x16_bf16(F##a2, F##b0, acc[2][0], 0, 0, 0);                        \
+  acc[2][1] = __builtin_amdgcn_mfma_f32_32x32x16_bf16(F##a2, F##b1, acc[2][1], 0, 0, 0);                        \
+  if (NJ >= 3) acc[2][NJ >= 3 ? 2 : 0] = __builtin_amdgcn_mfma_f32_32x32x16_bf16(F##a2, F##b2, acc[2][NJ >= 3 ? 2 : 0], 0, 0, 0); \
+  if (NJ == 4) acc[2][NJ - 1] = __builtin_amdgcn_mfma_f32_32x32x16_bf16(F##a2, F##b3, acc[2][NJ - 1], 0, 0, 0);  \
+  acc[3][0] = __builtin_amdgcn_mfma_f32_32x32x16_bf16(F##a3, F##b0, acc[3][0], 0, 0, 0);                        \
+  acc[3][1] = __builtin_amdgcn_mfma_f32_32x32x16_bf16(F##a3, F##b1, acc[3][1], 0, 0, 0);                        \
+  if (NJ >= 3) acc[3][NJ >= 3 ? 2 : 0] = __builtin_amdgcn_mfma_f32_32x32x16_bf16(F##a3, F##b2, acc[3][NJ >= 3 ? 2 : 0], 0, 0, 0); \
+  if (NJ == 4) acc[3][NJ - 1] = __builtin_amdgcn_mfma_f32_32x32x16_bf16(F##a3, F##b3, acc[3][NJ - 1], 0, 0, 0);
+#define BIG_COMPUTE(BUF)                 \
+  BIG_LOADF(f, aA0, aB0, BUF)            \
+  BIG_LOADF(h, aA1, aB1, BUF)            \
+  BIG_WAITF(NJ + 4, f)                   \
+  BIG_MFMA(f)                            \
+  BIG_WAITF(0, h)                        \
+  BIG_MFMA(h)
+  bf16x8 fa0, fa1, fa2, fa3, fb0, fb1, fb2, fb3, ha0, ha1, ha2, ha3, hb0, hb1, hb2, hb3;
+  fb2 = fb3 = hb2 = hb3 = bf16x8{0, 0, 0, 0, 0, 0, 0, 0};
+  const int nk = K >> 5;
+  const int klast = K - 32;
+  BIG_GLOAD(p, 0)
+  BIG_GLOAD(q, 32)
+  BIG_SSTORE(p, 0)
+  __syncthreads();
+  for (int kt = 0; kt < nk; kt += 2) {
+    {
+      int k0 = (kt + 2) << 5;
+      k0 = k0 > klast ? klast : k0;
+      BIG_GLOAD(p, k0)
+    }
+    BIG_COMPUTE(0)
+    BIG_SSTORE(q, 1)
+    __syncthreads();
+    {
+      int k0 = (kt + 3) << 5;
+      k0 = k0 > klast ? klast : k0;
+      BIG_GLOAD(q, k0)
+    }
+    BIG_COMPUTE(1)
+    BIG_SSTORE(p, 0)
+    __syncthreads();
+  }
+  epi(acc, n0 + wn * 128, m0 + wm * 32 * NJ, lane);
+}
+
+
+template <int NJ, class Epi>
+DEV void big_gemm_phase(const u16* A, int lda, const u16* B, int ldb, int K, int NF, int G, int bid, int nblk, char* smem,
+                        const Epi& epi) {
+  constexpr int TT = 64 * NJ;
+  const int NT = MR / TT;
+  if (nblk == 256) {
+    const int xcd = bid & 7, slot = bid >> 3;
+    const int rem = NT % 8;
+    const int TPX = NT / 8 + (xcd < rem ? 1 : 0);
+    const int t0 = xcd * (NT / 8) + (xcd < rem ? xcd : rem);
+    for (int j = slot; j < NF * TPX; j += 32) {
+      int f = (j / (G * TPX)) * G + j % G;
+      int t = t0 + (j / G) % TPX;
+      gemm_big<NJ>(A, lda, B, ldb, K, f * 256, t * TT, smem, epi);
+    }
+  } else {
+    for (int job = bid; job < NF * NT; job += nblk) gemm_big<NJ>(A, lda, B, ldb, K, (job % NF) * 256, (job / NF) * TT, smem, epi);
+  }
+}
+
+template <int NI, int NJ, class F>
+DEV void for_quads(f32x16 (&acc)[NI][NJ], int nW, int mW, int lane, F f) {
+#pragma unroll
+  for (int i = 0; i < NI; ++i)
+#pragma unroll
+    for (int j = 0; j < NJ; ++j)
 #pragma unroll
       for (int q = 0; q < 4; ++q) {
         int nf = nW + i * 32 + 8 * q + 4 * (lane >> 5);
@@ -150,13 +345,14 @@
 
 struct EpiInproj {
   const Params& P;
-  DEV void operator()(f32x16 (&acc)[2][2], int nW, int mW, int lane) const {
+  template <int NI, int NJ>
+  DEV void operator()(f32x16 (&acc)[NI][NJ], int nW, int mW, int lane) const {
     const int hi = lane >> 5;
 #pragma unroll
-    for (int i = 0; i < 2; ++i) {
+    for (int i = 0; i < NI; ++i) {
       const int nt = nW + i * 32;
 #pragma unroll
-      for (int j = 0; j < 2; ++j) {
+      for (int j = 0; j < NJ; ++j) {
         const int m = mW + j * 32 + (lane & 31);
         f32x16 a = acc[i][j];
         if (nt < 384) {
@@ -164,14 +360,14 @@
           for (int q = 0; q < 4; ++q) {
             int nf = nt + 8 * q + 4 * hi;
             int g = nf >> 4, h = nf & 15;
-            u16* dst = P.UB + ((size_t)(g * NCH + (m >> 5))) * 768 + (m & 31) * 16 + h;
+            u16* dst = P.UB() + ((size_t)(g * NCH + (m >> 5))) * 768 + (m & 31) * 16 + h;
             store_bf4(dst, a[4 * q], a[4 * q + 1], a[4 * q + 2], a[4 * q + 3]);
           }
         } else if (nt < 640) {
 #pragma unroll
           for (int q = 0; q < 4; ++q) {
             int nf = nt + 8 * q + 4 * hi - 384;
-            store_bf4(P.fbuf + (size_t)m * 256 + nf, a[4 * q], a[4 * q + 1], a[4 * q + 2], a[4 * q + 3]);
+            store_bf4(P.fbuf() + (size_t)m * 256 + nf, a[4 * q], a[4 * q + 1], a[4 * q + 2], a[4 * q + 3]);
           }
         } else if (nt < 1408) {
           const bool isq = nt < 1024;
@@ -191,7 +387,7 @@
             }
           }
           const float sc = isq ? 0.125f : 1.f;
-          u16* base = (isq ? P.qbuf : P.kbuf) + (size_t)m * 384 + off;
+          u16* base = (isq ? P.qbuf() : P.kbuf()) + (size_t)m * 384 + off;
 #pragma unroll
           for (int q = 0; q < 4; ++q)
             store_bf4(base + 8 * q + 4 * hi, a[4 * q] * sc, a[4 * q + 1] * sc, a[4 * q + 2] * sc, a[4 * q + 3] * sc);
@@ -200,9 +396,9 @@
           for (int r = 0; r < 16; ++r) {
             int feat = nt - 1408 + (r & 3) + 8 * (r >> 2) + 4 * hi;
             if (m < NLAT)
-              P.vT[((size_t)((m >> 13) * 384 + feat)) * SEQ + (m & (SEQ - 1))] = f2bf(a[r]);
+              P.vT()[((size_t)((m >> 13) * 384 + feat)) * SEQ + (m & (SEQ - 1))] = f2bf(a[r]);
             else
-              P.vTc[((size_t)(((m - NLAT) >> 8) * 384 + feat)) * LCX + ((m - NLAT) & 255)] = f2bf(a[r]);
+              P.vTc()[((size_t)(((m - NLAT) >> 8) * 384 + feat)) * LCX + ((m - NLAT) & 255)] = f2bf(a[r]);
           }
         }
       }
@@ -212,7 +408,8 @@
 
 struct EpiSsmEnd {
   float* Eg;
-  DEV void operator()(f32x16 (&acc)[2][2], int nW, int mW, int lane) const {
+  template <int NI, int NJ>
+  DEV void operator()(f32x16 (&acc)[NI][NJ], int nW, int mW, int lane) const {
     for_quads(acc, nW, mW, lane, [&](int nf, int m, float a, float b, float c, float d) {
       if (m < NCH) *(float4*)(Eg + (size_t)m * 256 + nf) = make_float4(a, b, c, d);
     });
@@ -228,7 +425,8 @@
 struct EpiSsmOut {
   u16* zb;
   int g;
-  DEV void operator()(f32x16 (&acc)[2][2], int nW, int mW, int lane) const {
+  template <int NI, int NJ>
+  DEV void operator()(f32x16 (&acc)[NI][NJ], int nW, int mW, int lane) const {
     for_quads(acc, nW, mW, lane, [&](int nf, int m, float a, float b, float c, float d) {
       if (m < NCH) {
         int t = nf >> 4, h = nf & 15;
@@ -242,7 +440,8 @@
 struct EpiGlu {
   const u16* zb;
   u16* yc;
-  DEV void operator()(f32x16 (&acc)[2][2], int nW, int mW, int lane) const {
+  template <int NI, int NJ>
+  DEV void operator()(f32x16 (&acc)[NI][NJ], int nW, int mW, int lane) const {
     for_quads(acc, nW, mW, lane, [&](int nf, int m, float a, float b, float c, float d) {
       uint2 zz = *(const uint2*)(zb + ((size_t)(nf >> 4) * MR + m) * 16 + (nf & 15));
       float z0 = bf2f((u16)(zz.x & 0xffff)), z1 = bf2f((u16)(zz.x >> 16));
@@ -255,7 +454,8 @@
 
 struct EpiFnetA {
   u16* A1b;
-  DEV void operator()(f32x16 (&acc)[2][2], int nW, int mW, int lane) const {
+  template <int NI, int NJ>
+  DEV void operator()(f32x16 (&acc)[NI][NJ], int nW, int mW, int lane) const {
     for_quads(acc, nW, mW, lane, [&](int nf, int m, float a, float b, float c, float d) {
       int k1 = nf >> 1;
       int cc = m >> 8, j = m & 255;
@@ -270,7 +470,8 @@
 
 struct EpiFnetCtx {
   u16* Gb;
-  DEV void operator()(f32x16 (&acc)[2][2], int nW, int mW, int lane) const {
+  template <int NI, int NJ>
+  DEV void operator()(f32x16 (&acc)[NI][NJ], int nW, int mW, int lane) const {
     for_quads(acc, nW, mW, lane, [&](int nf, int m, float a, float b, float c, float d) {
       int k = nf >> 1;
       const float s = 1.f / 128.f;
@@ -285,7 +486,8 @@
 
 struct EpiFnetC {
   u16* Gb;
-  DEV void operator()(f32x16 (&acc)[2][2], int nW, int mW, int lane) const {
+  template <int NI, int NJ>
+  DEV void operator()(f32x16 (&acc)[NI][NJ], int nW, int mW, int lane) const {
     for_quads(acc, nW, mW, lane, [&](int nf, int m, float a, float b, float c, float d) {
       int k2 = nf >> 1;
       const float s = 0.0013810679320049757f;
@@ -301,7 +503,8 @@
 struct EpiStoreBf {
   u16* dst;
   int ld, coff;
-  DEV void operator()(f32x16 (&acc)[2][2], int nW, int mW, int lane) const {
+  template <int NI, int NJ>
+  DEV void operator()(f32x16 (&acc)[NI][NJ], int nW, int mW, int lane) const {
     for_quads(acc, nW, mW, lane, [&](int nf, int m, float a, float b, float c, float d) {
       store_bf4(dst + (size_t)m * ld + coff + nf, a, b, c, d);
     });
@@ -310,23 +513,26 @@
 
 struct EpiGateUp {
   u16* hid;
-  DEV void operator()(f32x16 (&acc)[2][2], int nW, int mW, int lane) const {
+  template <int NI, int NJ>
+  DEV void operator()(f32x16 (&acc)[NI][NJ], int nW, int mW, int lane) const {
     const int hi = lane >> 5;
 #pragma unroll
-    for (int j = 0; j < 2; ++j) {
-      const int m = mW + j * 32 + (lane & 31);
-#pragma unroll
-      for (int q = 0; q < 4; ++q) {
-        float o[4];
-#pragma unroll
-        for (int e = 0; e < 4; ++e) {
-          float g = acc[0][j][4 * q + e], u = acc[1][j][4 * q + e];
-          o[e] = g / (1.f + __expf(-g)) * u;
+    for (int ip = 0; ip < NI / 2; ++ip)
+#pragma unroll
+      for (int j = 0; j < NJ; ++j) {
+        const int m = mW + j * 32 + (lane & 31);
+#pragma unroll
+        for (int q = 0; q < 4; ++q) {
+          float o[4];
+#pragma unroll
+          for (int e = 0; e < 4; ++e) {
+            float g = acc[2 * ip][j][4 * q + e], u = acc[2 * ip + 1][j][4 * q + e];
+            o[e] = g / (1.f + __expf(-g)) * u;
+          }
+          int col = (nW >> 6) * 32 + ip * 32 + 8 * q + 4 * hi;
+          store_bf4(hid + (size_t)m * DFF + col, o[0], o[1], o[2], o[3]);
         }
-        int col = (nW >> 6) * 32 + 8 * q + 4 * hi;
-        store_bf4(hid + (size_t)m * DFF + col, o[0], o[1], o[2], o[3]);
-      }
-    }
+      }
   }
 };
 
@@ -390,17 +596,17 @@
   const int tid = g_tid();
   if (job < PREP_TR) {
     int j = job;
-    if (j < 448) { transpose_tile(P.w_in + (size_t)layer * DM * INW, DM, INW, P.wt_in, 0, j / 28, j % 28, smem); return; }
+    if (j < 448) { transpose_tile(P.w_in + (size_t)layer * DM * INW, DM, INW, P.wt_in(), 0, j / 28, j % 28, smem); return; }
     j -= 448;
-    if (j < 256) { transpose_tile(P.w_out + (size_t)layer * DM * DM, DM, DM, P.wt_out, 0, j / 16, j % 16, smem); return; }
+    if (j < 256) { transpose_tile(P.w_out + (size_t)layer * DM * DM, DM, DM, P.wt_out(), 0, j / 16, j % 16, smem); return; }
     j -= 256;
-    if (j < 36) { transpose_tile(P.w_glu + (size_t)layer * 384 * 384, 384, 384, P.wt_glu, 0, j / 6, j % 6, smem); return; }
+    if (j < 36) { transpose_tile(P.w_glu + (size_t)layer * 384 * 384, 384, 384, P.wt_glu(), 0, j / 6, j % 6, smem); return; }
     j -= 36;
-    if (j < 704) { transpose_tile(P.w_gate + (size_t)layer * DM * DFF, DM, DFF, P.wt_gu, 1, j / 44, j % 44, smem); return; }
+    if (j < 704) { transpose_tile(P.w_gate + (size_t)layer * DM * DFF, DM, DFF, P.wt_gu(), 1, j / 44, j % 44, smem); return; }
     j -= 704;
-    if (j < 704) { transpose_tile(P.w_up + (size_t)layer * DM * DFF, DM, DFF, P.wt_gu, 2, j / 44, j % 44, smem); return; }
+    if (j < 704) { transpose_tile(P.w_up + (size_t)layer * DM * DFF, DM, DFF, P.wt_gu(), 2, j / 44, j % 44, smem); return; }
     j -= 704;
-    transpose_tile(P.w_down + (size_t)layer * DFF * DM, DFF, DM, P.wt_dn, 0, j / 16, j % 16, smem);
+    transpose_tile(P.w_down + (size_t)layer * DFF * DM, DFF, DM, P.wt_dn(), 0, j / 16, j % 16, smem);
     return;
   }
   job -= PREP_TR;
@@ -441,11 +647,12 @@
         const float* br = P.b_re + ((size_t)(((layer * 2 + dir) * 24 + g) * 64)) * 16 + hp;
         const float* bi = P.b_im + ((size_t)(((layer * 2 + dir) * 24 + g) * 64)) * 16 + hp;
         const float* cq = sCQ + ((dir * 16 + h) * 64) * 2;
+#pragma unroll 16
         for (int p = 0; p < 64; ++p) val += cq[p * 2] * br[p * 16] - cq[p * 2 + 1] * bi[p * 16];
       }
     }
     if (delta == 0 && h == hp) val += P.ssm_d[layer * 384 + g * 16 + h];
-    P.Ktau[(size_t)job * 256 + tid] = val;
+    P.Ktau()[(size_t)job * 256 + tid] = val;
     __syncthreads();
     return;
   }
@@ -464,8 +671,8 @@
       if (j == 0) {
         float tr, ti;
         lam_pow(are, aim, dt, 32, tr, ti);
-        P.lamT[((dir * 24 + g) * 64 + p) * 2] = tr;
-        P.lamT[((dir * 24 + g) * 64 + p) * 2 + 1] = ti;
+        P.lamT()[((dir * 24 + g) * 64 + p) * 2] = tr;
+        P.lamT()[((dir * 24 + g) * 64 + p) * 2 + 1] = ti;
       }
     }
     __syncthreads();
@@ -477,7 +684,7 @@
       float cr = P.c_re[ci], cim = P.c_im[ci];
       float pr = sP[p * 2], pi = sP[p * 2 + 1];
       float v = ri == 0 ? (cr * pr - cim * pi) : -(cr * pi + cim * pr);
-      P.A_out[((size_t)(g * 512 + j * 16 + h)) * 768 + 512 + dir * 128 + pc] = f2bf(v);
+      P.A_out()[((size_t)(g * 512 + j * 16 + h)) * 768 + 512 + dir * 128 + pc] = f2bf(v);
     }
     __syncthreads();
     return;
@@ -501,7 +708,7 @@
     {
       const int prow = tid >> 1, half = tid & 1, p = prow >> 1, ri = prow & 1;
       const size_t bbase = ((size_t)(((layer * 2 + dir) * 24 + g) * 64 + p)) * 16;
-      u16* dst = P.A_end + ((size_t)(g * 256 + dir * 128 + prow)) * 512 + jq * 64 + half * 32;
+      u16* dst = P.A_end() + ((size_t)(g * 256 + dir * 128 + prow)) * 512 + jq * 64 + half * 32;
 #pragma unroll
       for (int q = 0; q < 2; ++q) {
         int jj = half * 2 + q;
@@ -544,7 +751,7 @@
       }
       pk[jp] = pack2(sum2[0], sum2[1]);
     }
-    *(uint4*)(P.MWt + (size_t)n * 512 + ri * 256 + g * 64 + jg * 8) = make_uint4(pk[0], pk[1], pk[2], pk[3]);
+    *(uint4*)(P.MWt() + (size_t)n * 512 + ri * 256 + g * 64 + jg * 8) = make_uint4(pk[0], pk[1], pk[2], pk[3]);
   }
 }
 
@@ -552,12 +759,12 @@
   const int tid = g_tid();
   const int g = job >> 5, t = job & 31;
   const int h = tid >> 4, cgp = tid & 15;
-  u16* dst = P.A_out + ((size_t)(g * 512 + t * 16 + h)) * 768 + cgp * 32;
+  u16* dst = P.A_out() + ((size_t)(g * 512 + t * 16 + h)) * 768 + cgp * 32;
 #pragma unroll
   for (int q = 0; q < 2; ++q) {
     int sidx = cgp * 2 + q;
     int dI = t - sidx + 31;
-    const float4* src = (const float4*)(P.Ktau + ((size_t)(g * 63 + dI)) * 256 + h * 16);
+    const float4* src = (const float4*)(P.Ktau() + ((size_t)(g * 63 + dI)) * 256 + h * 16);
     float4 a = src[0], b = src[1], c = src[2], d = src[3];
     *(uint4*)(dst + q * 16) = make_uint4(pack2(a.x, a.y), pack2(a.z, a.w), pack2(b.x, b.y), pack2(b.z, b.w));
     *(uint4*)(dst + q * 16 + 8) = make_uint4(pack2(c.x, c.y), pack2(c.z, c.w), pack2(d.x, d.y), pack2(d.z, d.w));
@@ -583,7 +790,7 @@
     const int n = cb * 32 + cl;
     const float* W = P.w_mod + (size_t)layer * DM * 6144 + n;
     float a0 = 0.f, a1 = 0.f, a2 = 0.f;
-#pragma unroll 8
+#pragma unroll 16
     for (int k = kg * 128; k < kg * 128 + 128; ++k) {
       float wv = W[(size_t)k * 6144];
       a0 += sv[k] * wv;
@@ -598,7 +805,7 @@
       int v = tid >> 5, c2 = tid & 31;
       float s = P.b_mod[layer * 6144 + cb * 32 + c2];
       for (int q = 0; q < 8; ++q) s += red[(q * 3 + v) * 32 + c2];
-      P.mod[(layer * 3 + v) * 6144 + cb * 32 + c2] = s;
+      P.mod()[(layer * 3 + v) * 6144 + cb * 32 + c2] = s;
     }
     __syncthreads();
     return;
@@ -611,7 +818,7 @@
       int row = idx >> 7, r = idx & 127;
       int k1 = row >> 1, ri = row & 1;
       float fr = (float)((k1 * r) & 127) * (1.f / 128.f);
-      P.D128[idx] = f2bf(ri ? -hw_sin_rev(fr) : hw_cos_rev(fr));
+      P.D128()[idx] = f2bf(ri ? -hw_sin_rev(fr) : hw_cos_rev(fr));
     }
     return;
   }
@@ -623,7 +830,7 @@
       int row = idx >> 8, l = idx & 255;
       int k = row >> 1, ri = row & 1;
       float fr = (float)((k * l) & 255) * (1.f / 256.f);
-      P.D256[idx] = f2bf(ri ? -hw_sin_rev(fr) : hw_cos_rev(fr));
+      P.D256()[idx] = f2bf(ri ? -hw_sin_rev(fr) : hw_cos_rev(fr));
     }
     return;
   }
@@ -637,7 +844,7 @@
       float fr = (float)((cc * (k1 + 128 * k2)) & 8191) * (1.f / 8192.f);
       float cs = hw_cos_rev(fr), sn = hw_sin_rev(fr);
       float v = (ri == rj) ? cs : (ri == 0 ? sn : -sn);
-      P.Tmat[idx] = f2bf(v);
+      P.Tmat()[idx] = f2bf(v);
     }
   }
 }
@@ -649,65 +856,80 @@
 }
 DEV float sq4(float4 v) { return v.x * v.x + v.y * v.y + v.z * v.z + v.w * v.w; }
 
-DEV void rowop(const Params& P, int kind, int layer, int m, int lane) {
+constexpr int NR = 4;
+DEV void rowop(const Params& P, int kind, int layer, int m0, int lane) {
   const bool last = layer == 1;
-  if (kind == 2 && last && m >= NLAT) return;
-  const int mi = m < NLAT ? (m >> 13) : 2;
-  float* resid = m < NLAT ? P.out + (size_t)m * DM : P.xctx + (size_t)(m - NLAT) * DM;
+  if (kind == 2 && last && m0 >= NLAT) return;
+  const int mi = m0 < NLAT ? (m0 >> 13) : 2;
+  float* resid = m0 < NLAT ? P.out + (size_t)m0 * DM : P.xctx() + (size_t)(m0 - NLAT) * DM;
   const float* xin;
   if (kind == 0 || (kind == 1 && layer == 0))
-    xin = m < NLAT ? P.x + (size_t)m * DM : P.ctx + (size_t)(m - NLAT) * DM;
+    xin = m0 < NLAT ? P.x + (size_t)m0 * DM : P.ctx + (size_t)(m0 - NLAT) * DM;
   else
     xin = resid;
-  const float* modv = P.mod + (size_t)(layer * 3 + mi) * 6144;
-  float4 v[4];
-#pragma unroll
-  for (int i = 0; i < 4; ++i) v[i] = ld4(xin + i * 256 + lane * 4);
+  const float* modv = P.mod() + (size_t)(layer * 3 + mi) * 6144;
+  float4 v[NR][4];
+#pragma unroll
+  for (int r = 0; r < NR; ++r)
+#pragma unroll
+    for (int i = 0; i < 4; ++i) v[r][i] = ld4(xin + (size_t)r * DM + i * 256 + lane * 4);
   if (kind != 0) {
     const float* gpost = (kind == 1 ? P.g_post_mix : P.g_post_ffn) + layer * DM;
     const float* gate = modv + (kind == 1 ? 2048 : 5120);
-    float4 o[4];
-    float ss = 0.f;
-#pragma unroll
-    for (int i = 0; i < 4; ++i) {
-      o[i] = ldbf4(P.obuf + (size_t)m * DM + i * 256 + lane * 4);
-      ss += sq4(o[i]);
-    }
-    ss = wave_sum(ss);
-    float rinv = rsqrtf(ss * (1.f / DM) + EPS);
+    float4 o[NR][4];
+    float ss[NR];
+#pragma unroll
+    for (int r = 0; r < NR; ++r) {
+      ss[r] = 0.f;
+#pragma unroll
+      for (int i = 0; i < 4; ++i) {
+        o[r][i] = ldbf4(P.obuf() + (size_t)(m0 + r) * DM + i * 256 + lane * 4);
+        ss[r] += sq4(o[r][i]);
+      }
+    }
+    float rinv[NR];
+#pragma unroll
+    for (int r = 0; r < NR; ++r) rinv[r] = rsqrtf(wave_sum(ss[r]) * (1.f / DM) + EPS);
 #pragma unroll
     for (int i = 0; i < 4; ++i) {
       float4 gp = ld4(gpost + i * 256 + lane * 4), gt = ld4(gate + i * 256 + lane * 4);
-      v[i].x += gt.x * (o[i].x * rinv * gp.x);
-      v[i].y += gt.y * (o[i].y * rinv * gp.y);
-      v[i].z += gt.z * (o[i].z * rinv * gp.z);
-      v[i].w += gt.w * (o[i].w * rinv * gp.w);
-    }
-    if (kind == 2 && last) {
-#pragma unroll
-      for (int i = 0; i < 4; ++i) *(float4*)(P.out + (size_t)m * DM + i * 256 + lane * 4) = v[i];
-      return;
-    }
-#pragma unroll
-    for (int i = 0; i < 4; ++i) *(float4*)(resid + i * 256 + lane * 4) = v[i];
+#pragma unroll
+      for (int r = 0; r < NR; ++r) {
+        v[r][i].x += gt.x * (o[r][i].x * rinv[r] * gp.x);
+        v[r][i].y += gt.y * (o[r][i].y * rinv[r] * gp.y);
+        v[r][i].z += gt.z * (o[r][i].z * rinv[r] * gp.z);
+        v[r][i].w += gt.w * (o[r][i].w * rinv[r] * gp.w);
+      }
+    }
+    float* dst = (kind == 2 && last) ? P.out + (size_t)m0 * DM : resid;
+#pragma unroll
+    for (int r = 0; r < NR; ++r)
+#pragma unroll
+      for (int i = 0; i < 4; ++i) *(float4*)(dst + (size_t)r * DM + i * 256 + lane * 4) = v[r][i];
+    if (kind == 2 && last) return;
   }
   const int la = kind == 2 ? layer + 1 : layer;
   const float* gpre = (kind == 1 ? P.g_pre_ffn : P.g_pre_mix) + la * DM;
-  const float* mv = P.mod + (size_t)(la * 3 + mi) * 6144;
+  const float* mv = P.mod() + (size_t)(la * 3 + mi) * 6144;
   const float* sh = mv + (kind == 1 ? 3072 : 0);
   const float* sc = mv + (kind == 1 ? 4096 : 1024);
-  float ss = 0.f;
-#pragma unroll
-  for (int i = 0; i < 4; ++i) ss += sq4(v[i]);
-  ss = wave_sum(ss);
-  float rinv = rsqrtf(ss * (1.f / DM) + EPS);
+  float rinv2[NR];
+#pragma unroll
+  for (int r = 0; r < NR; ++r) {
+    float ss = 0.f;
+#pragma unroll
+    for (int i = 0; i < 4; ++i) ss += sq4(v[r][i]);
+    rinv2[r] = rsqrtf(wave_sum(ss) * (1.f / DM) + EPS);
+  }
 #pragma unroll
   for (int i = 0; i < 4; ++i) {
     int col = i * 256 + lane * 4;
     float4 gp = ld4(gpre + col), s1 = ld4(sc + col), s0 = ld4(sh + col);
-    store_bf4(P.abuf + (size_t)m * DM + col, v[i].x * rinv * gp.x * (1.f + s1.x) + s0.x,
-              v[i].y * rinv * gp.y * (1.f + s1.y) + s0.y, v[i].z * rinv * gp.z * (1.f + s1.z) + s0.z,
-              v[i].w * rinv * gp.w * (1.f + s1.w) + s0.w);
+#pragma unroll
+    for (int r = 0; r < NR; ++r)
+      store_bf4(P.abuf() + (size_t)(m0 + r) * DM + col, v[r][i].x * rinv2[r] * gp.x * (1.f + s1.x) + s0.x,
+                v[r][i].y * rinv2[r] * gp.y * (1.f + s1.y) + s0.y, v[r][i].z * rinv2[r] * gp.z * (1.f + s1.z) + s0.z,
+                v[r][i].w * rinv2[r] * gp.w * (1.f + s1.w) + s0.w);
   }
 }
 
@@ -725,7 +947,7 @@
   } else {
     mq = NLAT + b * LCX + cgp * 16 + qi;
   }
-  const u16* qp = P.qbuf + (size_t)mq * 384 + h * 64 + g * 8;
+  const u16* qp = P.qbuf() + (size_t)mq * 384 + h * 64 + g * 8;
   const bf16x8 qf0 = *(const bf16x8*)qp, qf1 = *(const bf16x8*)(qp + 32);
   f32x4 o[4];
 #pragma unroll
@@ -741,18 +963,18 @@
     if (win) {
       int tok0 = (rs + kb) * 64 + cb;
       krow0 = (size_t)b * SEQ + tok0;
-      vbase = P.vT + ((size_t)(b * 384 + h * 64)) * SEQ + tok0;
+      vbase = P.vT() + ((size_t)(b * 384 + h * 64)) * SEQ + tok0;
       vld = SEQ;
     } else {
       int kc = (isctx ? kb : kb - 8) * 32;
       krow0 = (size_t)NLAT + b * LCX + kc;
-      vbase = P.vTc + ((size_t)(b * 384 + h * 64)) * LCX + kc;
+      vbase = P.vTc() + ((size_t)(b * 384 + h * 64)) * LCX + kc;
       vld = LCX;
     }
     f32x4 s[2];
 #pragma unroll
     for (int t = 0; t < 2; ++t) {
-      const u16* kp = P.kbuf + (krow0 + t * 16 + qi) * 384 + h * 64 + g * 8;
+      const u16* kp = P.kbuf() + (krow0 + t * 16 + qi) * 384 + h * 64 + g * 8;
       bf16x8 k0 = *(const bf16x8*)kp, k1 = *(const bf16x8*)(kp + 32);
       f32x4 z = {0.f, 0.f, 0.f, 0.f};
       z = __builtin_amdgcn_mfma_f32_16x16x32_bf16(k0, qf0, z, 0, 0, 0);
@@ -806,7 +1028,7 @@
   const float inv = 1.f / l;
 #pragma unroll
   for (int d = 0; d < 4; ++d)
-    store_bf4(P.ycat + (size_t)mq * DM + 640 + h * 64 + d * 16 + g * 4, o[d][0] * inv, o[d][1] * inv, o[d][2] * inv,
+    store_bf4(P.ycat() + (size_t)mq * DM + 640 + h * 64 + d * 16 + g * 4, o[d][0] * inv, o[d][1] * inv, o[d][2] * inv,
               o[d][3] * inv);
 }
 
@@ -817,24 +1039,27 @@
   combo /= 24;
   const int dir = combo & 1, b = combo >> 1;
   const int p = pg * 8 + (lane & 7), seg = lane >> 3;
-  const float lr = P.lamT[((dir * 24 + g) * 64 + p) * 2], li = P.lamT[((dir * 24 + g) * 64 + p) * 2 + 1];
+  const float lr = P.lamT()[((dir * 24 + g) * 64 + p) * 2], li = P.lamT()[((dir * 24 + g) * 64 + p) * 2 + 1];
   auto chunk_of = [&](int n) {
     if (n < 8) return 512 + b * 8 + (dir ? 7 - n : n);
     int c = n - 8;
     return b * 256 + (dir ? 255 - c : c);
   };
-  float2 e[33];
   float cr = 0.f, ci = 0.f;
-#pragma unroll
-  for (int i = 0; i < 33; ++i) {
-    size_t row = (size_t)(g * NCH + chunk_of(seg * 33 + i));
-    e[i] = *(const float2*)(P.E + row * 256 + dir * 128 + p * 2);
-  }
-#pragma unroll
-  for (int i = 0; i < 33; ++i) {
-    float nr = lr * cr - li * ci + e[i].x, ni = lr * ci + li * cr + e[i].y;
-    cr = nr;
-    ci = ni;
+#pragma unroll 1
+  for (int bt = 0; bt < 3; ++bt) {
+    float2 e[11];
+#pragma unroll
+    for (int i = 0; i < 11; ++i) {
+      size_t row = (size_t)(g * NCH + chunk_of(seg * 33 + bt * 11 + i));
+      e[i] = *(const float2*)(P.E() + row * 256 + dir * 128 + p * 2);
+    }
+#pragma unroll
+    for (int i = 0; i < 11; ++i) {
+      float nr = lr * cr - li * ci + e[i].x, ni = lr * ci + li * cr + e[i].y;
+      cr = nr;
+      ci = ni;
+    }
   }
   float sr = lr, si = li;
 #pragma unroll
@@ -856,13 +1081,22 @@
   }
   cr = stR;
   ci = stI;
-#pragma unroll
-  for (int i = 0; i < 33; ++i) {
-    size_t row = (size_t)(g * NCH + chunk_of(seg * 33 + i));
-    *(unsigned*)(P.UB + row * 768 + 512 + dir * 128 + p * 2) = pack2(cr, ci);
-    float nr = lr * cr - li * ci + e[i].x, ni = lr * ci + li * cr + e[i].y;
-    cr = nr;
-    ci = ni;
+#pragma unroll 1
+  for (int bt = 0; bt < 3; ++bt) {
+    float2 e[11];
+#pragma unroll
+    for (int i = 0; i < 11; ++i) {
+      size_t row = (size_t)(g * NCH + chunk_of(seg * 33 + bt * 11 + i));
+      e[i] = *(const float2*)(P.E() + row * 256 + dir * 128 + p * 2);
+    }
+#pragma unroll
+    for (int i = 0; i < 11; ++i) {
+      size_t row = (size_t)(g * NCH + chunk_of(seg * 33 + bt * 11 + i));
+      *(unsigned*)(P.UB() + row * 768 + 512 + dir * 128 + p * 2) = pack2(cr, ci);
+      float nr = lr * cr - li * ci + e[i].x, ni = lr * ci + li * cr + e[i].y;
+      cr = nr;
+      ci = ni;
+    }
   }
 }
 
@@ -876,9 +1110,9 @@
     return;
   }
   if (ph == 1) {
-    for (int job = bid; job < MR / 4 + EXPAND_N; job += nblk) {
-      if (job < MR / 4) rowop(P, 0, 0, job * 4 + w, lane);
-      else expand_job(P, job - MR / 4);
+    for (int job = bid; job < MR / 16 + EXPAND_N; job += nblk) {
+      if (job < MR / 16) rowop(P, 0, 0, (job * 4 + w) * NR, lane);
+      else expand_job(P, job - MR / 16);
     }
     return;
   }
@@ -886,12 +1120,9 @@
   switch (sub) {
     case 0: {
       EpiInproj epi{P};
-      const int nexp = layer == 1 ? EXPAND_N : 0;
-      for (int job = bid; job < 14 * 132 + nexp; job += nblk) {
-        if (job >= 14 * 132) { expand_job(P, job - 14 * 132); continue; }
-        int mt = job / 14, nt = job % 14;
-        gemm_tile<0>(P.wt_in, DM, P.abuf, DM, DM, nt * 128, mt * 128, MR, smem, epi);
-      }
+      big_gemm_phase<2>(P.wt_in(), DM, P.abuf(), DM, DM, 7, 7, bid, nblk, smem, epi);
+      if (layer == 1)
+        for (int job = bid; job < EXPAND_N; job += nblk) expand_job(P, job);
     } break;
     case 1: {
       const int J0 = 1536, J1 = J0 + 48, J2 = J1 + 240, J3 = J2 + 512, J4 = J3 + 16;
@@ -906,20 +1137,20 @@
         } else if (job < J2) {
           int j = job - J1;
           int g = j / 10, t = j % 10;
-          EpiSsmEnd epi{P.E + (size_t)g * NCH * 256};
-          gemm_tile<0>(P.A_end + (size_t)g * 256 * 512, 512, P.UB + (size_t)g * NCH * 768, 768, 512, (t & 1) * 128,
+          EpiSsmEnd epi{P.E() + (size_t)g * NCH * 256};
+          gemm_tile<0>(P.A_end() + (size_t)g * 256 * 512, 512, P.UB() + (size_t)g * NCH * 768, 768, 512, (t & 1) * 128,
                            (t >> 1) * 128, NCH, smem, epi);
         } else if (job < J3) {
           int j = job - J2;
           int b = j >> 8, t = j & 255;
-          EpiFnetA epi{P.A1 + (size_t)b * 128 * 128 * 256};
-          gemm_tile<1>(P.D128, 128, P.fbuf + (size_t)b * SEQ * 256, 64 * 256, 128, (t & 1) * 128, (t >> 1) * 128,
+          EpiFnetA epi{P.A1() + (size_t)b * 128 * 128 * 256};
+          gemm_tile<1>(P.D128(), 128, P.fbuf() + (size_t)b * SEQ * 256, 64 * 256, 128, (t & 1) * 128, (t >> 1) * 128,
                           64 * 256, smem, epi);
         } else {
           int j = job - J3;
           int b = j >> 3, t = j & 7;
-          EpiFnetCtx epi{P.Gbuf + (size_t)(NLAT + b * LCX) * 512};
-          gemm_tile<1>(P.D256, 256, P.fbuf + (size_t)(NLAT + b * LCX) * 256, 256, 256, (t & 3) * 128, (t >> 2) * 128,
+          EpiFnetCtx epi{P.Gbuf() + (size_t)(NLAT + b * LCX) * 512};
+          gemm_tile<1>(P.D256(), 256, P.fbuf() + (size_t)(NLAT + b * LCX) * 256, 256, 256, (t & 3) * 128, (t >> 2) * 128,
                           256, smem, epi);
         }
       }
@@ -931,15 +1162,15 @@
       for (int job = bid; job < 480 + 512; job += nblk) {
         if (job < 480) {
           int g = job / 20, t = job % 20;
-          EpiSsmOut epi{P.zbuf, g};
-          gemm_tile<0>(P.A_out + (size_t)g * 512 * 768, 768, P.UB + (size_t)g * NCH * 768, 768, 768, (t & 3) * 128,
+          EpiSsmOut epi{P.zbuf(), g};
+          gemm_tile<0>(P.A_out() + (size_t)g * 512 * 768, 768, P.UB() + (size_t)g * NCH * 768, 768, 768, (t & 3) * 128,
                        (t >> 2) * 128, NCH, smem, epi);
         } else {
           int j = job - 480;
           int bk = j >> 1, t = j & 1;
           int k1 = bk & 127, b = bk >> 7;
-          EpiFnetC epi{P.Gbuf + (size_t)(b * SEQ + k1) * 512};
-          gemm_tile<1>(P.Tmat + (size_t)k1 * 128 * 128, 128, P.A1 + (size_t)bk * 128 * 256, 256, 128, 0, t * 128, 256,
+          EpiFnetC epi{P.Gbuf() + (size_t)(b * SEQ + k1) * 512};
+          gemm_tile<1>(P.Tmat() + (size_t)k1 * 128 * 128, 128, P.A1() + (size_t)bk * 128 * 256, 256, 128, 0, t * 128, 256,
                        smem, epi);
         }
       }
@@ -947,38 +1178,35 @@
     case 4: {
       for (int job = bid; job < 396 + 264; job += nblk) {
         if (job < 396) {
-          EpiGlu epi{P.zbuf, P.ycat};
-          gemm_tile<2>(P.wt_glu, 384, P.zbuf, 384, 384, (job % 3) * 128, (job / 3) * 128, MR, smem, epi);
+          EpiGlu epi{P.zbuf(), P.ycat()};
+          gemm_tile<2>(P.wt_glu(), 384, P.zbuf(), 384, 384, (job % 3) * 128, (job / 3) * 128, MR, smem, epi);
         } else {
           int j = job - 396;
-          EpiStoreBf epi{P.ycat, DM, 384};
-          gemm_tile<0>(P.MWt, 512, P.Gbuf, 512, 512, (j & 1) * 128, (j >> 1) * 128, MR, smem, epi);
+          EpiStoreBf epi{P.ycat(), DM, 384};
+          gemm_tile<0>(P.MWt(), 512, P.Gbuf(), 512, 512, (j & 1) * 128, (j >> 1) * 128, MR, smem, epi);
         }
       }
     } break;
     case 5: {
-      EpiStoreBf epi{P.obuf, DM, 0};
-      for (int job = bid; job < 8 * 132; job += nblk)
-        gemm_tile<0>(P.wt_out, DM, P.ycat, DM, DM, (job & 7) * 128, (job >> 3) * 128, MR, smem, epi);
+      EpiStoreBf epi{P.obuf(), DM, 0};
+      big_gemm_phase<3>(P.wt_out(), DM, P.ycat(), DM, DM, 4, 4, bid, nblk, smem, epi);
     } break;
     case 6: {
-      for (int job = bid; job < MR / 4; job += nblk) rowop(P, 1, layer, job * 4 + w, lane);
+      for (int job = bid; job < MR / 16; job += nblk) rowop(P, 1, layer, (job * 4 + w) * NR, lane);
     } break;
     case 7: {
-      EpiGateUp epi{P.hidden};
-      for (int job = bid; job < 44 * 132; job += nblk)
-        gemm_tile<0>(P.wt_gu, DM, P.abuf, DM, DM, (job % 44) * 128, (job / 44) * 128, MR, smem, epi);
+      EpiGateUp epi{P.hidden()};
+      big_gemm_phase<3>(P.wt_gu(), DM, P.abuf(), DM, DM, 22, 2, bid, nblk, smem, epi);
     } break;
     case 8: {
-      EpiStoreBf epi{P.obuf, DM, 0};
-      for (int job = bid; job < 8 * 132; job += nblk)
-        gemm_tile<0>(P.wt_dn, DFF, P.hidden, DFF, DFF, (job & 7) * 128, (job >> 3) * 128, MR, smem, epi);
+      EpiStoreBf epi{P.obuf(), DM, 0};
+      big_gemm_phase<3>(P.wt_dn(), DFF, P.hidden(), DFF, DFF, 4, 4, bid, nblk, smem, epi);
     } break;
     case 9: {
-      const int nrow = MR / 4;
+      const int nrow = MR / 16;
       const int total = nrow + (layer == 0 ? PREP_N : 0);
       for (int job = bid; job < total; job += nblk) {
-        if (job < nrow) rowop(P, 2, layer, job * 4 + w, lane);
+        if (job < nrow) rowop(P, 2, layer, (job * 4 + w) * NR, lane);
         else prep_job(P, 1, job - nrow, smem);
       }
     } break;
@@ -1040,11 +1268,22 @@
   }
   nloc = __builtin_amdgcn_readfirstlane(nloc);
   nx = __builtin_amdgcn_readfirstlane(nx);
+  unsigned round = 0;
   for (int ph = 0; ph < NPH; ++ph) {
     int bid = blockIdx.x;
     asm volatile("" : "+s"(bid));
     run_phase(P, ph, bid, gridDim.x, smem);
-    if (ph + 1 < NPH) grid_barrier(bar, (unsigned)(ph + 1), xcc, nloc, nx);
+#ifdef PROBE_DUP
+    {
+      const int sub = ph < 2 ? 10 + ph : (ph - 2) % 10;
+      if ((PROBE_DUP >> sub) & 1) {
+        grid_barrier(bar, ++round, xcc, nloc, nx);
+        asm volatile("" : "+s"(bid));
+        run_phase(P, ph, bid, gridDim.x, smem);
+      }
+    }
+#endif
+    if (ph + 1 < NPH) grid_barrier(bar, ++round, xcc, nloc, nx);
   }
 }
 #endif
@@ -1059,49 +1298,12 @@
   p.w_fourier = in[18]; p.rpb = in[19]; p.w_out = in[20]; p.g_pre_ffn = in[21]; p.g_post_ffn = in[22];
   p.w_gate = in[23]; p.w_up = in[24]; p.w_down = in[25];
   p.out = (float*)d_out;
-  char* ws = (char*)d_ws;
-  size_t off = 0;
-  auto alloc = [&](size_t bytes) { char* r = ws + off; off += (bytes + 255) & ~(size_t)255; return r; };
-  p.wt_in = (u16*)alloc((size_t)INW * DM * 2);
-  p.wt_out = (u16*)alloc((size_t)DM * DM * 2);
-  p.wt_glu = (u16*)alloc((size_t)384 * 384 * 2);
-  p.wt_gu = (u16*)alloc((size_t)2 * DFF * DM * 2);
-  p.wt_dn = (u16*)alloc((size_t)DM * DFF * 2);
-  p.A_out = (u16*)alloc((size_t)24 * 512 * 768 * 2);
-  p.A_end = (u16*)alloc((size_t)24 * 256 * 512 * 2);
-  p.D128 = (u16*)alloc(256 * 128 * 2);
-  p.D256 = (u16*)alloc(512 * 256 * 2);
-  p.Tmat = (u16*)alloc((size_t)128 * 128 * 128 * 2);
-  p.MWt = (u16*)alloc(256 * 512 * 2);
-  p.lamT = (float*)alloc(2 * 24 * 64 * 2 * 4);
-  p.Ktau = (float*)alloc((size_t)24 * 63 * 256 * 4);
-  p.mod = (float*)alloc(2 * 3 * 6144 * 4);
-  p.abuf = (u16*)alloc((size_t)MR * DM * 2);
-  p.xctx = (float*)alloc((size_t)NCTX * DM * 4);
-  unsigned* bar = (unsigned*)alloc(XB_WORDS * 4);
-  char* R = ws + off;
-  size_t roff = 0;
-  auto ralloc = [&](size_t bytes) { char* r = R + roff; roff += (bytes + 255) & ~(size_t)255; return r; };
-  p.ycat = (u16*)ralloc((size_t)MR * DM * 2);
-  p.UB = (u16*)ralloc((size_t)24 * NCH * 768 * 2);
-  p.fbuf = (u16*)ralloc((size_t)MR * 256 * 2);
-  p.qbuf = (u16*)ralloc((size_t)MR * 384 * 2);
-  p.kbuf = (u16*)ralloc((size_t)MR * 384 * 2);
-  p.vT = (u16*)ralloc((size_t)2 * 384 * SEQ * 2);
-  p.vTc = (u16*)ralloc((size_t)2 * 384 * LCX * 2);
-  p.E = (float*)ralloc((size_t)24 * NCH * 256 * 4);
-  p.A1 = (u16*)ralloc((size_t)2 * 128 * 128 * 256 * 2);
-  p.Gbuf = (u16*)ralloc((size_t)MR * 512 * 2);
-  p.zbuf = p.qbuf;
-  p.hidden = (u16*)R;
-  const size_t hid_bytes = (((size_t)MR * DFF * 2) + 255) & ~(size_t)255;
-  p.obuf = (u16*)(R + hid_bytes);
-  size_t rneed = hid_bytes + (size_t)MR * DM * 2;
-  if (rneed > roff) roff = rneed;
-  if (off + roff > ws_size) {
-    fprintf(stderr, "workspace too small: need %zu have %zu\n", off + roff, ws_size);
+  p.ws = (char*)d_ws;
+  if (WS_NEED > ws_size) {
+    fprintf(stderr, "workspace too small: need %zu have %zu\n", (size_t)WS_NEED, ws_size);
     return;
   }
+  unsigned* bar = (unsigned*)(p.ws + O_bar);
 #if MK_MULTI
   for (int ph = 0; ph < NPH; ++ph) phase_kernel<<<dim3(1024), dim3(256), 0, stream>>>(p, ph);
 #else
```

Measured after the change: 2.735 ms. 1.08x faster.
